# Kernel optimization log

Measured on AMD Instinct MI355X. Metric: run time of the kernel, lower is better.

## Reference

```python
"""Hybrid streaming encoder trunk (4 layers), one inference step for two request groups sharing weights.

Each layer: x += W_out(concat[shortconv_group, chunkband_attention_group, mlstm_group](RMSNorm(x) @ W_in));
            x += squared_relu(RMSNorm(x) @ W_up) @ W_down.
The mixing width D_MODEL is split into three parallel head groups reading one combined projection:
  A short gated conv (D/4 channels), B chunk-band attention with QK-norm + clipped relative bias (D/2, 128-dim heads),
  C mLSTM matrix memory (D/4, 128-dim heads), chunkwise-parallel with exact per-token recurrence.

Inputs:
  x_prompt (BATCH, SEQ, D_MODEL), x_sample (DEC_BATCH, DEC_SEQ, D_MODEL)
  cache_att_k, cache_att_v (DEPTH, DEC_BATCH, min(BAND_PAST, PAST_LEN), ATT_HEADS, ATT_HEAD_DIM)  post-QK-norm K rows / V rows
  state_conv (DEPTH, DEC_BATCH, CONV_WIDTH-1, CONV_DIM)  last conv input rows (C*x_in)
  state_mlstm_c (DEPTH, DEC_BATCH, ML_HEADS, ML_HEAD_DIM, ML_HEAD_DIM)  stabilised sum_s w_s k_s v_s^T  (C transposed)
  state_mlstm_n (DEPTH, DEC_BATCH, ML_HEADS, ML_HEAD_DIM), state_mlstm_m (DEPTH, DEC_BATCH, ML_HEADS)
  followed by the per-layer weights stacked along a leading DEPTH axis.
Output tuple:
  (y_prompt (BATCH, SEQ, D_MODEL), y_sample (DEC_BATCH, DEC_SEQ, D_MODEL),
   p_conv (DEPTH, BATCH, 2, CONV_DIM), p_k, p_v (DEPTH, BATCH, min(BAND_PAST, SEQ), ATT_HEADS, ATT_HEAD_DIM),
   p_c (DEPTH, BATCH, ML_HEADS, ML_HEAD_DIM, ML_HEAD_DIM), p_n (DEPTH, BATCH, ML_HEADS, ML_HEAD_DIM), p_m (DEPTH, BATCH, ML_HEADS),
   s_conv (DEPTH, DEC_BATCH, 2, CONV_DIM), s_k, s_v (DEPTH, DEC_BATCH, DEC_SEQ, ATT_HEADS, ATT_HEAD_DIM),
   s_c, s_n, s_m with leading dims (DEPTH, DEC_BATCH))
"""
import jax, jax.numpy as jnp
from jax import lax
import numpy as np

D_MODEL = 2048
BATCH = 4
SEQ = 8192
DEPTH = 4
DEC_BATCH = 8
DEC_SEQ = 32
PAST_LEN = 1024

CHUNK = 64
CONV_DIM = D_MODEL // 4
CONV_WIDTH = 3
ATT_HEAD_DIM = 128
ATT_DIM = D_MODEL // 2
ATT_HEADS = ATT_DIM // ATT_HEAD_DIM
BAND_CHUNKS = 8
BAND_PAST = BAND_CHUNKS * CHUNK
BAND_LEN = BAND_PAST + CHUNK
MAX_REL = 128
ML_HEAD_DIM = 128
ML_DIM = D_MODEL // 4
ML_HEADS = ML_DIM // ML_HEAD_DIM
D_FF = 4 * D_MODEL
EPS = 1e-6
NEG_INF = -1e30
IN_SPLITS = (CONV_DIM, CONV_DIM, CONV_DIM, ATT_DIM, ATT_DIM, ATT_DIM, ML_DIM, ML_DIM, ML_DIM, ML_DIM, ML_HEADS, ML_HEADS)
IN_DIM = sum(IN_SPLITS)


def rmsnorm(x, g):
    xf = x.astype(jnp.float32)
    y = xf * lax.rsqrt(jnp.mean(xf * xf, axis=-1, keepdims=True) + EPS)
    return (y * g.astype(jnp.float32)).astype(x.dtype)


def split_proj(proj):
    idx = [int(i) for i in np.cumsum(IN_SPLITS)[:-1]]
    return jnp.split(proj, idx, axis=-1)


def short_conv(xa, gate_b, gate_c, conv_w, buf):
    u = gate_c * xa
    u_ext = jnp.concatenate([buf.astype(u.dtype), u], axis=1)
    L = u.shape[1]
    y = sum(conv_w[j] * u_ext[:, j:j + L] for j in range(CONV_WIDTH))
    return gate_b * y, u_ext[:, -(CONV_WIDTH - 1):]


def band_attention(q, k, v, q_pos, k_pos, k_valid, rel_bias):
    s = jnp.einsum('bqhd,bkhd->bhqk', q, k).astype(jnp.float32) * (ATT_HEAD_DIM ** -0.5)
    rel = jnp.clip(q_pos[:, None] - k_pos[None, :], -MAX_REL, MAX_REL) + MAX_REL
    s = s + rel_bias.astype(jnp.float32)[:, rel][None]
    s = jnp.where(k_valid[None, None, None, :], s, NEG_INF)
    p = jax.nn.softmax(s, axis=-1)
    return jnp.einsum('bhqk,bkhd->bqhd', p.astype(v.dtype), v)


def prompt_attention(q, k, v, rel_bias):
    B, L = q.shape[0], q.shape[1]
    nc = L // CHUNK
    pad = ((0, 0), (BAND_PAST, 0), (0, 0), (0, 0))
    kp = jnp.pad(k, pad)
    vp = jnp.pad(v, pad)

    def one_chunk(c):
        start = c * CHUNK
        qc = lax.dynamic_slice_in_dim(q, start, CHUNK, axis=1)
        kb = lax.dynamic_slice_in_dim(kp, start, BAND_LEN, axis=1)
        vb = lax.dynamic_slice_in_dim(vp, start, BAND_LEN, axis=1)
        q_pos = start + jnp.arange(CHUNK)
        k_pos = start - BAND_PAST + jnp.arange(BAND_LEN)
        return band_attention(qc, kb, vb, q_pos, k_pos, k_pos >= 0, rel_bias)

    out = lax.map(one_chunk, jnp.arange(nc))
    return out.transpose(1, 0, 2, 3, 4).reshape(B, L, ATT_HEADS, ATT_HEAD_DIM)


def mlstm_chunk(state, q, k, v, log_i, log_f):
    c0, n0, m0 = state
    L = q.shape[2]
    b = jnp.cumsum(log_f, axis=-1)
    causal = jnp.tril(jnp.ones((L, L), dtype=bool))
    d = jnp.where(causal, b[..., :, None] - b[..., None, :] + log_i[..., None, :], -jnp.inf)
    inter = b + m0[..., None]
    m = jnp.maximum(inter, jnp.max(d, axis=-1))
    w_intra = jnp.exp(d - m[..., None])
    w_inter = jnp.exp(inter - m)
    s = jnp.einsum('bhtd,bhsd->bhts', q, k) * w_intra
    num = w_inter[..., None] * jnp.einsum('bhtd,bhde->bhte', q, c0) + jnp.einsum('bhts,bhse->bhte', s, v)
    den = w_inter * jnp.einsum('bhtd,bhd->bht', q, n0) + jnp.sum(s, axis=-1)
    h = num / jnp.maximum(jnp.abs(den), jnp.exp(-m))[..., None]
    b_last = b[..., -1]
    g = b_last[..., None] - b + log_i
    m_new = jnp.maximum(b_last + m0, jnp.max(g, axis=-1))
    w_state = jnp.exp(g - m_new[..., None])
    decay = jnp.exp(b_last + m0 - m_new)
    kw = k * w_state[..., None]
    c_new = decay[..., None, None] * c0 + jnp.einsum('bhsd,bhse->bhde', kw, v)
    n_new = decay[..., None] * n0 + jnp.sum(kw, axis=2)
    return (c_new, n_new, m_new), h


def mlstm_prompt(q, k, v, li, lf):
    B, L = q.shape[0], q.shape[1]
    nc = L // CHUNK

    def to_chunks4(a):
        return a.reshape(B, nc, CHUNK, ML_HEADS, ML_HEAD_DIM).transpose(1, 0, 3, 2, 4)

    def to_chunks3(a):
        return a.reshape(B, nc, CHUNK, ML_HEADS).transpose(1, 0, 3, 2)

    init = (jnp.zeros((B, ML_HEADS, ML_HEAD_DIM, ML_HEAD_DIM), jnp.float32),
            jnp.zeros((B, ML_HEADS, ML_HEAD_DIM), jnp.float32),
            jnp.zeros((B, ML_HEADS), jnp.float32))

    def step(carry, xs):
        return mlstm_chunk(carry, *xs)

    xs = (to_chunks4(q), to_chunks4(k), to_chunks4(v), to_chunks3(li), to_chunks3(lf))
    final, h = lax.scan(step, init, xs)
    h = h.transpose(1, 0, 3, 2, 4).reshape(B, L, ML_HEADS, ML_HEAD_DIM)
    return h, final


def mlstm_sample(q, k, v, li, lf, state):
    st = tuple(a.astype(jnp.float32) for a in state)
    new_state, h = mlstm_chunk(st, q.transpose(0, 2, 1, 3), k.transpose(0, 2, 1, 3), v.transpose(0, 2, 1, 3),
                               li.transpose(0, 2, 1), lf.transpose(0, 2, 1))
    return h.transpose(0, 2, 1, 3), new_state


def trunk_layer(x, conv_buf, past_k, past_v, ml_state, norm_mix_g, w_in, conv_w, q_norm_g, k_norm_g, rel_bias,
                b_igate, b_fgate, mlstm_norm_g, w_out, norm_mlp_g, w_up, w_down):
    B, L, _ = x.shape
    h = rmsnorm(x, norm_mix_g)
    xa, gb, gc, q, k, v, mq, mk, mv, mo, ig, fg = split_proj(h @ w_in)
    ya, conv_new = short_conv(xa, gb, gc, conv_w, conv_buf)
    q = rmsnorm(q.reshape(B, L, ATT_HEADS, ATT_HEAD_DIM), q_norm_g)
    k = rmsnorm(k.reshape(B, L, ATT_HEADS, ATT_HEAD_DIM), k_norm_g)
    v = v.reshape(B, L, ATT_HEADS, ATT_HEAD_DIM)
    if past_k is None:
        att = prompt_attention(q, k, v, rel_bias)
        keep = min(BAND_PAST, L)
        k_rows, v_rows = k[:, L - keep:], v[:, L - keep:]
    else:
        lc = past_k.shape[1]
        kb = jnp.concatenate([past_k.astype(k.dtype), k], axis=1)
        vb = jnp.concatenate([past_v.astype(v.dtype), v], axis=1)
        k_pos = jnp.arange(-lc, L)
        att = band_attention(q, kb, vb, jnp.arange(L), k_pos, jnp.ones((lc + L,), dtype=bool), rel_bias)
        k_rows, v_rows = k, v
    mq = mq.reshape(B, L, ML_HEADS, ML_HEAD_DIM).astype(jnp.float32)
    mk = mk.reshape(B, L, ML_HEADS, ML_HEAD_DIM).astype(jnp.float32) * (ML_HEAD_DIM ** -0.5)
    mv = mv.reshape(B, L, ML_HEADS, ML_HEAD_DIM).astype(jnp.float32)
    li = (ig + b_igate).astype(jnp.float32)
    lf = jax.nn.log_sigmoid((fg + b_fgate).astype(jnp.float32))
    if ml_state is None:
        h_ml, ml_new = mlstm_prompt(mq, mk, mv, li, lf)
    else:
        h_ml, ml_new = mlstm_sample(mq, mk, mv, li, lf, ml_state)
    yc = rmsnorm(h_ml, mlstm_norm_g.reshape(ML_HEADS, ML_HEAD_DIM)).astype(x.dtype)
    yc = yc * jax.nn.sigmoid(mo).reshape(B, L, ML_HEADS, ML_HEAD_DIM)
    mixed = jnp.concatenate([ya, att.reshape(B, L, ATT_DIM), yc.reshape(B, L, ML_DIM)], axis=-1)
    x = x + mixed @ w_out
    h2 = rmsnorm(x, norm_mlp_g)
    x = x + jnp.square(jax.nn.relu(h2 @ w_up)) @ w_down
    return x, conv_new, k_rows, v_rows, ml_new


def setup_inputs(seed: int = 0) -> dict:
    key = jax.random.key(seed)
    ks = jax.random.split(key, 24)

    def nrm(k, shape, scale):
        return jax.random.normal(k, shape, jnp.float32) * scale

    att_rows = min(BAND_PAST, PAST_LEN)
    return {
        "x_prompt": nrm(ks[0], (BATCH, SEQ, D_MODEL), 1.0),
        "x_sample": nrm(ks[1], (DEC_BATCH, DEC_SEQ, D_MODEL), 1.0),
        "cache_att_k": nrm(ks[2], (DEPTH, DEC_BATCH, att_rows, ATT_HEADS, ATT_HEAD_DIM), 1.0),
        "cache_att_v": nrm(ks[3], (DEPTH, DEC_BATCH, att_rows, ATT_HEADS, ATT_HEAD_DIM), 1.0),
        "state_conv": nrm(ks[4], (DEPTH, DEC_BATCH, CONV_WIDTH - 1, CONV_DIM), 1.0),
        "state_mlstm_c": nrm(ks[5], (DEPTH, DEC_BATCH, ML_HEADS, ML_HEAD_DIM, ML_HEAD_DIM), 0.5),
        "state_mlstm_n": nrm(ks[6], (DEPTH, DEC_BATCH, ML_HEADS, ML_HEAD_DIM), 0.5),
        "state_mlstm_m": nrm(ks[7], (DEPTH, DEC_BATCH, ML_HEADS), 1.0),
        "norm_mix_g": 1.0 + nrm(ks[8], (DEPTH, D_MODEL), 0.05),
        "w_in": nrm(ks[9], (DEPTH, D_MODEL, IN_DIM), D_MODEL ** -0.5),
        "conv_w": nrm(ks[10], (DEPTH, CONV_WIDTH, CONV_DIM), CONV_WIDTH ** -0.5),
        "q_norm_g": 1.0 + nrm(ks[11], (DEPTH, ATT_HEAD_DIM), 0.05),
        "k_norm_g": 1.0 + nrm(ks[12], (DEPTH, ATT_HEAD_DIM), 0.05),
        "rel_bias": nrm(ks[13], (DEPTH, ATT_HEADS, 2 * MAX_REL + 1), 0.2),
        "b_igate": nrm(ks[14], (DEPTH, ML_HEADS), 0.1),
        "b_fgate": jnp.linspace(3.0, 6.0, ML_HEADS, dtype=jnp.float32)[None, :] + nrm(ks[15], (DEPTH, ML_HEADS), 0.1),
        "mlstm_norm_g": 1.0 + nrm(ks[16], (DEPTH, ML_DIM), 0.05),
        "w_out": nrm(ks[17], (DEPTH, D_MODEL, D_MODEL), D_MODEL ** -0.5),
        "norm_mlp_g": 1.0 + nrm(ks[18], (DEPTH, D_MODEL), 0.05),
        "w_up": nrm(ks[19], (DEPTH, D_MODEL, D_FF), D_MODEL ** -0.5),
        "w_down": nrm(ks[20], (DEPTH, D_FF, D_MODEL), D_FF ** -0.5),
    }


def reference(x_prompt, x_sample, cache_att_k, cache_att_v, state_conv, state_mlstm_c, state_mlstm_n, state_mlstm_m,
              norm_mix_g, w_in, conv_w, q_norm_g, k_norm_g, rel_bias, b_igate, b_fgate, mlstm_norm_g, w_out,
              norm_mlp_g, w_up, w_down):
    yp, ys = x_prompt, x_sample
    pc, pk, pv, pcc, pn, pm = [], [], [], [], [], []
    sc, sk, sv, scc, sn, sm = [], [], [], [], [], []
    for l in range(DEPTH):
        params = (norm_mix_g[l], w_in[l], conv_w[l], q_norm_g[l], k_norm_g[l], rel_bias[l], b_igate[l], b_fgate[l],
                  mlstm_norm_g[l], w_out[l], norm_mlp_g[l], w_up[l], w_down[l])
        zero_buf = jnp.zeros((yp.shape[0], CONV_WIDTH - 1, CONV_DIM), yp.dtype)
        yp, cb, kr, vr, (c_, n_, m_) = trunk_layer(yp, zero_buf, None, None, None, *params)
        pc.append(cb); pk.append(kr); pv.append(vr); pcc.append(c_); pn.append(n_); pm.append(m_)
        ys, cb, kr, vr, (c_, n_, m_) = trunk_layer(ys, state_conv[l], cache_att_k[l], cache_att_v[l],
                                                   (state_mlstm_c[l], state_mlstm_n[l], state_mlstm_m[l]), *params)
        sc.append(cb); sk.append(kr); sv.append(vr); scc.append(c_); sn.append(n_); sm.append(m_)
    p_conv, p_k, p_v = jnp.stack(pc), jnp.stack(pk), jnp.stack(pv)
    p_c, p_n, p_m = jnp.stack(pcc), jnp.stack(pn), jnp.stack(pm)
    s_conv, s_k, s_v = jnp.stack(sc), jnp.stack(sk), jnp.stack(sv)
    s_c, s_n, s_m = jnp.stack(scc), jnp.stack(sn), jnp.stack(sm)
    return (yp, ys, p_conv, p_k, p_v, p_c, p_n, p_m, s_conv, s_k, s_v, s_c, s_n, s_m)
```

## Files before the change

### kernel.hip

```cpp
#include <hip/hip_runtime.h>
#include <cstdio>
#include <cstdint>

#ifndef MK_PER_PHASE
#define MK_PER_PHASE 0
#endif

#ifndef PH_EN
#define PH_EN 0x3ff
#endif
#ifndef PE_EN
#define PE_EN 0xf
#endif
#ifndef WGM_B
#define WGM_B 4
#endif
#ifndef WGM_F
#define WGM_F 4
#endif
#ifndef WGM_H
#define WGM_H 4
#endif
#ifndef WGM_I
#define WGM_I 4
#endif
#ifndef PH_DUP
#define PH_DUP 0
#endif
#define LAS __attribute__((address_space(3)))
#define GAS __attribute__((address_space(1)))
typedef unsigned short bf16;
typedef short bf16x8 __attribute__((ext_vector_type(8)));
typedef short s16x4 __attribute__((ext_vector_type(4)));
typedef float f32x2 __attribute__((ext_vector_type(2)));
typedef float f32x4 __attribute__((ext_vector_type(4)));
typedef float f32x16 __attribute__((ext_vector_type(16)));
typedef unsigned u32x2 __attribute__((ext_vector_type(2)));
typedef unsigned u32x4 __attribute__((ext_vector_type(4)));

constexpr int D = 2048, NB = 4, SEQ = 8192, DEPTH = 4, SBATCH = 8, SSEQ = 32;
constexpr int MP = NB * SEQ, MS = SBATCH * SSEQ, MR = MP + MS;
constexpr int NH = 8, HD = 128, MH = 4;
constexpr int NPROJ = 6656, IN_DIM = 6664, FF = 8192;
constexpr int C_XA = 0, C_GB = 512, C_GC = 1024, C_Q = 1536, C_K = 2560, C_V = 3584, C_MQ = 4608, C_MK = 5120, C_MV = 5632, C_MO = 6144;
constexpr int KEEP = 512;
constexpr int SKV_ROWS = 640;
constexpr float EPS = 1e-6f;
constexpr float LOG2E = 1.4426950408889634f;
constexpr int NGRP = SEQ / 256;

constexpr size_t O_YP = 0, O_YS = O_YP + (size_t)MP * D, O_PCONV = O_YS + (size_t)MS * D, O_PK = O_PCONV + (size_t)DEPTH * NB * 2 * 512,
                 O_PV = O_PK + (size_t)DEPTH * NB * KEEP * 1024, O_PC = O_PV + (size_t)DEPTH * NB * KEEP * 1024, O_PN = O_PC + (size_t)DEPTH * NB * MH * HD * HD,
                 O_PM = O_PN + (size_t)DEPTH * NB * MH * HD, O_SCONV = O_PM + (size_t)DEPTH * NB * MH, O_SK = O_SCONV + (size_t)DEPTH * SBATCH * 2 * 512,
                 O_SV = O_SK + (size_t)DEPTH * SBATCH * SSEQ * 1024, O_SC = O_SV + (size_t)DEPTH * SBATCH * SSEQ * 1024, O_SN = O_SC + (size_t)DEPTH * SBATCH * MH * HD * HD,
                 O_SM = O_SN + (size_t)DEPTH * SBATCH * MH * HD, O_END = O_SM + (size_t)DEPTH * SBATCH * MH;

constexpr size_t al256(size_t x) { return (x + 255) / 256 * 256; }
constexpr size_t WS_CTL = 0, CTL_BYTES = 1u << 20;
constexpr size_t WS_WIN = CTL_BYTES;
constexpr size_t WS_WOUT = WS_WIN + (size_t)NPROJ * D * 2;
constexpr size_t WS_WUP = WS_WOUT + (size_t)D * D * 2;
constexpr size_t WS_WDN = WS_WUP + (size_t)FF * D * 2;
constexpr size_t WS_H = WS_WDN + (size_t)D * FF * 2;
constexpr size_t WS_XB = WS_H + (size_t)MR * D * 2;
constexpr size_t WS_BIG = WS_XB + (size_t)MR * D * 2;
constexpr size_t BIG_BYTES = (size_t)MR * FF * 2;
constexpr size_t WS_CLOC = WS_BIG + al256((size_t)MR * NPROJ * 2);
constexpr size_t WS_C0 = WS_CLOC + (size_t)16 * NGRP * HD * HD * 4;
constexpr size_t WS_NLOC = WS_C0 + (size_t)16 * NGRP * HD * HD * 2;
constexpr size_t WS_N0 = WS_NLOC + (size_t)16 * NGRP * HD * 4;
constexpr size_t WS_MSC = WS_N0 + (size_t)16 * NGRP * HD * 4;
constexpr size_t WS_MIX_END = WS_MSC + (size_t)16 * NGRP * 4 * 4;
static_assert(WS_MIX_END <= WS_BIG + BIG_BYTES, "mLSTM scratch fits in the free top of BIG");
constexpr size_t WS_GATE = WS_BIG + BIG_BYTES;
constexpr size_t SKV_IMG = (size_t)SBATCH * SKV_ROWS * 1024 * 2;
constexpr size_t WS_SK = WS_GATE + (size_t)MR * 8 * 4;
constexpr size_t WS_SV = WS_SK + 2 * SKV_IMG;
constexpr size_t WS_RSTD = WS_SV + 2 * SKV_IMG;
constexpr size_t WS_PART = WS_RSTD + (size_t)MR * 4;
constexpr size_t WS_PARTS = WS_PART + (size_t)8 * MP * 4;
constexpr size_t WS_END = WS_PARTS + (size_t)32 * MS * 4;
static_assert(WS_END <= 1235000000ull, "workspace budget");

constexpr int RING_BYTES = 131072;
constexpr int MISC_OFF = RING_BYTES;
constexpr int SCR_OFF = MISC_OFF + 256;
constexpr int LDS_BYTES = 147456;
constexpr int NWAVES = 8, NTHREADS = 512;

__device__ __forceinline__ unsigned cvtpk(float lo, float hi) { unsigned r; asm volatile("v_cvt_pk_bf16_f32 %0, %1, %2" : "=v"(r) : "v"(lo), "v"(hi)); return r; }
__device__ __forceinline__ float bflo(unsigned w) { return __uint_as_float(w << 16); }
__device__ __forceinline__ float bfhi(unsigned w) { return __uint_as_float(w & 0xffff0000u); }
__device__ __forceinline__ float bf2f(bf16 b) { return __uint_as_float(((unsigned)b) << 16); }
__device__ __forceinline__ float shx(float v, int o, int lane) { return __int_as_float(__builtin_amdgcn_ds_bpermute((lane ^ o) << 2, __float_as_int(v))); }
__device__ __forceinline__ float shup(float v, int o, int lane) { const int s = lane - o; return __int_as_float(__builtin_amdgcn_ds_bpermute((s < 0 ? lane : s) << 2, __float_as_int(v))); }
__device__ __forceinline__ float wave_sum(float v, int lane) {
#pragma unroll
    for (int o = 1; o < 64; o <<= 1) v += shx(v, o, lane);
    return v;
}
__device__ __forceinline__ float fast_rsqrt(float x) { return __builtin_amdgcn_rsqf(x); }
__device__ __forceinline__ float fast_exp(float x) { return __builtin_amdgcn_exp2f(x * 1.4426950408889634f); }
__device__ __forceinline__ float fast_log(float x) { return __builtin_amdgcn_logf(x) * 0.6931471805599453f; }
__device__ __forceinline__ float opaque_zero() { float z; asm volatile("v_mov_b32 %0, 0" : "=v"(z)); return z; }
#define LDS_WAIT() asm volatile("s_waitcnt lgkmcnt(0)" ::: "memory")
#define VM_WAIT() asm volatile("s_waitcnt vmcnt(0)" ::: "memory")
#define SBAR() __builtin_amdgcn_sched_barrier(0)

namespace pg8 {
typedef unsigned short bf16_t;
constexpr int MP_ROWS = 32768;
constexpr int BM = 256, BK = 64, HALF = 128, HTB = HALF * BK * 2, STAGE_BYTES = 8 * HTB, NXCD = 8, WGM = 4;
__host__ __device__ __forceinline__ int lds_byte(int r, int c) { const int st = (r >> 4) * 2 + (c >> 5), rr = r & 15, cc = c & 31, ob = rr * 64 + cc * 2; return st * 1024 + (ob ^ (((ob >> 9) & 1) << 5)); }
__host__ __device__ __forceinline__ void stage_rc(int b, int& R, int& C) { const int st = b / 1024, sb = b % 1024, swz = sb ^ (((sb >> 9) & 1) << 5); R = (st >> 1) * 16 + swz / 64; C = (st & 1) * 32 + (swz % 64) / 2; }
__host__ __device__ __forceinline__ int perm32(int rho) { const int n = rho >> 4, i = rho & 15; return 8 * (i >> 2) + 4 * n + (i & 3); }
struct Unit { int pm, pn; };
struct Gemm { const bf16_t* A; const bf16_t* Bt; int M, N, K; };
struct StaticOrder {
    int nM, nN, nwg, G, c, wgm;
    __host__ __device__ void init(int M, int N, int G_, int c_, int wgm_ = WGM) { nM = M / BM; nN = N / BM; nwg = nM * nN; G = G_; c = c_; wgm = wgm_; }
    __host__ __device__ bool next(int i, Unit& u) const {
        const long L = (long)i * G + c; if (L >= nwg) return false;
        int wgid = (int)L; { const int q = nwg / NXCD, r = nwg % NXCD, xcd = wgid % NXCD, off = wgid / NXCD; wgid = (xcd < r ? xcd * (q + 1) : r * (q + 1) + (xcd - r) * q) + off; }
        const int nig = wgm * nN, gid = wgid / nig, fm = gid * wgm, gsz = (nM - fm) < wgm ? (nM - fm) : wgm;
        u.pm = fm + ((wgid % nig) % gsz); u.pn = (wgid % nig) / gsz; return true;
    }
    __device__ __forceinline__ void a_ready(const Unit&) const {}
    __device__ __forceinline__ void done(const Unit&) const {}
};
template <int ACT  > struct EpiBf16 {
    static constexpr bool PERM = true, AFTER_DRAIN = false;
    static constexpr bool RSL = true;
    bf16_t* O; int ldc; const float* rstd; LAS float* T; int npart;
    __device__ __forceinline__ void rs_fetch(const Unit& u, int tid, int par) const { if (rstd && tid < BM) {
        float v;
        if (npart) { float s = 0.f;
#pragma unroll
            for (int p = 0; p < 8; ++p) s += rstd[(size_t)p * MP_ROWS + u.pm * BM + tid];
            v = fast_rsqrt(s * (1.0f / 2048.0f) + 1e-6f); }
        else v = rstd[u.pm * BM + tid];
        (T + 2048 + par * BM)[tid] = v; } }
    __device__ __forceinline__ void operator()(const f32x4 (&acc)[2][2][4][2], const Unit& u, int wr, int wc, int fr, int fq, int par) const {
        const int row0 = u.pm * BM + wr * 64 + fr; const int col0 = u.pn * BM + wc * 32 + 8 * fq;
#pragma unroll
        for (int ai = 0; ai < 2; ++ai)
#pragma unroll
            for (int m = 0; m < 4; ++m) { bf16_t* rowp = O + (size_t)(row0 + ai * HALF + m * 16) * ldc + col0; const float rsv = rstd ? (T + 2048 + par * BM)[wr * 64 + fr + ai * HALF + m * 16] : 1.0f;
#pragma unroll
                for (int bj = 0; bj < 2; ++bj) { f32x4 v0 = acc[ai][bj][m][0] * rsv, v1 = acc[ai][bj][m][1] * rsv;
                    if (ACT == 1) {
#pragma unroll
                        for (int j = 0; j < 4; ++j) { const float a = fmaxf(v0[j], 0.f), b = fmaxf(v1[j], 0.f); v0[j] = a * a; v1[j] = b * b; } }
                    u32x4 w; w.x = cvtpk(v0[0], v0[1]); w.y = cvtpk(v0[2], v0[3]); w.z = cvtpk(v1[0], v1[1]); w.w = cvtpk(v1[2], v1[3]);
                    *(u32x4*)(rowp + bj * HALF) = w; } }
    }
};
struct EpiProj {
    static constexpr bool PERM = true, AFTER_DRAIN = false;
    static constexpr bool RSL = true;
    bf16_t* O; int ldc; const float* gq; const float* gk; LAS float* T; const float* rstd;
    __device__ __forceinline__ void rs_fetch(const Unit& u, int tid, int par) const { if (tid < BM) (T + 2048 + par * BM)[tid] = rstd[u.pm * BM + tid]; }
    __device__ __forceinline__ void operator()(const f32x4 (&acc)[2][2][4][2], const Unit& u, int wr, int wc, int fr, int fq, int par) const {
        const int row0 = u.pm * BM + wr * 64 + fr; const int col0 = u.pn * BM + wc * 32 + 8 * fq;
        const bool isqk = (u.pn >= 6) && (u.pn < 14);
        float rs[2][4];
#pragma unroll
        for (int ai = 0; ai < 2; ++ai)
#pragma unroll
            for (int m = 0; m < 4; ++m) rs[ai][m] = (T + 2048 + par * BM)[wr * 64 + fr + ai * HALF + m * 16];
        if (!isqk) {
#pragma unroll
            for (int ai = 0; ai < 2; ++ai)
#pragma unroll
                for (int m = 0; m < 4; ++m) { bf16_t* rowp = O + (size_t)(row0 + ai * HALF + m * 16) * ldc + col0;
#pragma unroll
                    for (int bj = 0; bj < 2; ++bj) { const f32x4 v0 = acc[ai][bj][m][0] * rs[ai][m], v1 = acc[ai][bj][m][1] * rs[ai][m];
                        u32x4 w; w.x = cvtpk(v0[0], v0[1]); w.y = cvtpk(v0[2], v0[3]); w.z = cvtpk(v1[0], v1[1]); w.w = cvtpk(v1[2], v1[3]);
                        *(u32x4*)(rowp + bj * HALF) = w; } }
            return;
        }
        const int lane = fr + 16 * fq;
        float ss[2][4][2];
#pragma unroll
        for (int ai = 0; ai < 2; ++ai)
#pragma unroll
            for (int m = 0; m < 4; ++m)
#pragma unroll
                for (int bj = 0; bj < 2; ++bj) { const f32x4 v0 = acc[ai][bj][m][0] * rs[ai][m], v1 = acc[ai][bj][m][1] * rs[ai][m];
                    float s = (v0[0] * v0[0] + v0[1] * v0[1]) + (v0[2] * v0[2] + v0[3] * v0[3]) + (v1[0] * v1[0] + v1[1] * v1[1]) + (v1[2] * v1[2] + v1[3] * v1[3]);
                    s += shx(s, 16, lane); s += shx(s, 32, lane); ss[ai][m][bj] = s; }
        if (fq == 0) {
#pragma unroll
            for (int ai = 0; ai < 2; ++ai)
#pragma unroll
                for (int m = 0; m < 4; ++m)
#pragma unroll
                    for (int bj = 0; bj < 2; ++bj) T[(ai * HALF + wr * 64 + m * 16 + fr) * 8 + bj * 4 + wc] = ss[ai][m][bj];
        }
        asm volatile("s_waitcnt lgkmcnt(0)" ::: "memory"); __builtin_amdgcn_s_barrier(); asm volatile("" ::: "memory");
        const float* gg = ((u.pn < 10) ? gq : gk) + wc * 32 + 8 * fq;
        const f32x4 g0 = *(const f32x4*)gg, g1 = *(const f32x4*)(gg + 4);
#pragma unroll
        for (int ai = 0; ai < 2; ++ai)
#pragma unroll
            for (int m = 0; m < 4; ++m) { bf16_t* rowp = O + (size_t)(row0 + ai * HALF + m * 16) * ldc + col0;
#pragma unroll
                for (int bj = 0; bj < 2; ++bj) { const f32x4 t = *(const LAS f32x4*)(T + (ai * HALF + wr * 64 + m * 16 + fr) * 8 + bj * 4);
                    const float rq = fast_rsqrt(((t[0] + t[1]) + (t[2] + t[3])) * (1.0f / 128.0f) + 1e-6f) * rs[ai][m];
                    const f32x4 v0 = acc[ai][bj][m][0] * rq * g0, v1 = acc[ai][bj][m][1] * rq * g1;
                    u32x4 w; w.x = cvtpk(v0[0], v0[1]); w.y = cvtpk(v0[2], v0[3]); w.z = cvtpk(v1[0], v1[1]); w.w = cvtpk(v1[2], v1[3]);
                    *(u32x4*)(rowp + bj * HALF) = w; } }
    }
};
struct EpiResAdd {
    static constexpr bool RSL = false;
    static constexpr bool PERM = true, AFTER_DRAIN = false;
    bf16_t* XB; float* Y; int ldc; bool fin; float* part; LAS float* T;
    __device__ __forceinline__ void operator()(const f32x4 (&acc)[2][2][4][2], const Unit& u, int wr, int wc, int fr, int fq, int) const {
        const int row0 = u.pm * BM + wr * 64 + fr, col0 = u.pn * BM + wc * 32 + 8 * fq;
        float ss[2][4];
#pragma unroll
        for (int ai = 0; ai < 2; ++ai)
#pragma unroll
            for (int m = 0; m < 4; ++m) ss[ai][m] = 0.f;
        u32x4 r[2][4][2];
#pragma unroll
        for (int ai = 0; ai < 2; ++ai)
#pragma unroll
            for (int m = 0; m < 4; ++m)
#pragma unroll
                for (int bj = 0; bj < 2; ++bj) r[ai][m][bj] = *(const u32x4*)(XB + (size_t)(row0 + ai * HALF + m * 16) * ldc + col0 + bj * HALF);
#pragma unroll
        for (int ai = 0; ai < 2; ++ai)
#pragma unroll
            for (int m = 0; m < 4; ++m)
#pragma unroll
                for (int bj = 0; bj < 2; ++bj) { const u32x4 w = r[ai][m][bj]; const f32x4 a0 = acc[ai][bj][m][0], a1 = acc[ai][bj][m][1];
                    const f32x4 v0 = (f32x4){bflo(w.x) + a0[0], bfhi(w.x) + a0[1], bflo(w.y) + a0[2], bfhi(w.y) + a0[3]}, v1 = (f32x4){bflo(w.z) + a1[0], bfhi(w.z) + a1[1], bflo(w.w) + a1[2], bfhi(w.w) + a1[3]};
                    const size_t off = (size_t)(row0 + ai * HALF + m * 16) * ldc + col0 + bj * HALF;
                    ss[ai][m] += (v0[0] * v0[0] + v0[1] * v0[1]) + (v0[2] * v0[2] + v0[3] * v0[3]) + (v1[0] * v1[0] + v1[1] * v1[1]) + (v1[2] * v1[2] + v1[3] * v1[3]);
                    if (fin) { *(f32x4*)(Y + off) = v0; *(f32x4*)(Y + off + 4) = v1; }
                    else { u32x4 o; o.x = cvtpk(v0[0], v0[1]); o.y = cvtpk(v0[2], v0[3]); o.z = cvtpk(v1[0], v1[1]); o.w = cvtpk(v1[2], v1[3]); *(u32x4*)(XB + off) = o; } }
        if (part) {
            const int lane = fr + 16 * fq;
#pragma unroll
            for (int ai = 0; ai < 2; ++ai)
#pragma unroll
                for (int m = 0; m < 4; ++m) { float s = ss[ai][m]; s += shx(s, 16, lane); s += shx(s, 32, lane);
                    if (fq == 0) T[(ai * HALF + wr * 64 + m * 16 + fr) * 4 + wc] = s; }
            asm volatile("s_waitcnt lgkmcnt(0)" ::: "memory"); __builtin_amdgcn_s_barrier(); asm volatile("" ::: "memory");
            const int tid = (wr * 4 + wc) * 64 + lane;
            if (tid < BM) { const f32x4 t = *(const LAS f32x4*)(T + tid * 4); part[(size_t)u.pn * MP_ROWS + u.pm * BM + tid] = (t[0] + t[1]) + (t[2] + t[3]); }
        }
    }
};

template <class Epi, class Sched, bool ALIGN_EPI = false, bool SP2 = false>
__device__ __forceinline__ void gemm_phase(LAS unsigned char* lds, const Gemm g, const Sched& S, const Epi& E, const int wave_) {
    int ln_; asm volatile("v_mbcnt_lo_u32_b32 %0, -1, 0\n\tv_mbcnt_hi_u32_b32 %0, -1, %0" : "=v"(ln_)); const int tid = wave_ * 64 + ln_;
    const int wid = __builtin_amdgcn_readfirstlane(tid >> 6), lane = tid & 63, wr = wid >> 2, wc = wid & 3, fr = lane & 15, fq = lane >> 4;
    const int K = g.K, nt = K / BK;
    unsigned voffA[2], voffB[2];
#pragma unroll
    for (int i = 0; i < 2; ++i) { int R, C; stage_rc(tid * 16 + i * 8192, R, C); const int Rb = Epi::PERM ? ((R & ~31) + perm32(R & 31)) : R;
        voffA[i] = (unsigned)(R * K + C) * 2u; voffB[i] = (unsigned)(Rb * K + C) * 2u; }
    const size_t kstep = (size_t)(BK * 2);
    const size_t hstep = (size_t)HALF * K * 2;
    const size_t tstep = 2 * hstep;
    const unsigned ldsw = (unsigned)wid * 1024u;
    const int aoff = lds_byte(wr * 64 + fr, fq * 8), boff = lds_byte(wc * 32 + fr, fq * 8);
#define PG8_SA(b, h) (((b) * 2 + (h)) * HTB)
#define PG8_SB(b, h) ((4 + (b) * 2 + (h)) * HTB)
#define PG8_STAGE(bufoff, gbase, voff) do { _Pragma("unroll") for (int _i = 0; _i < 2; ++_i) \
        __builtin_amdgcn_global_load_lds((const unsigned*)((const char*)(gbase) + (voff)[_i]), (LAS unsigned*)(lds + (bufoff) + ldsw + _i * 8192), 16, 0, 0); } while (0)
#define PG8_LDA(dst, b, h) do { _Pragma("unroll") for (int m = 0; m < 4; ++m) _Pragma("unroll") for (int k = 0; k < 2; ++k) dst[m][k] = *(const LAS bf16x8*)(lds + PG8_SA(b, h) + aoff + m * 2048 + k * 1024); } while (0)
#define PG8_LDB(dst, b, h) do { _Pragma("unroll") for (int n = 0; n < 2; ++n) _Pragma("unroll") for (int k = 0; k < 2; ++k) dst[n][k] = *(const LAS bf16x8*)(lds + PG8_SB(b, h) + boff + n * 2048 + k * 1024); } while (0)
#define PG8_MMA(ai, bj, At, Bt) do { __builtin_amdgcn_s_setprio(1); _Pragma("unroll") for (int m = 0; m < 4; ++m) _Pragma("unroll") for (int n = 0; n < 2; ++n) _Pragma("unroll") for (int k = 0; k < 2; ++k) \
        acc[ai][bj][m][n] = __builtin_amdgcn_mfma_f32_16x16x32_bf16(Bt[n][k], At[m][k], acc[ai][bj][m][n], 0, 0, 0); __builtin_amdgcn_s_setprio(0); } while (0)
#define PG8_WAIT_V(n) asm volatile("s_waitcnt vmcnt(" #n ")" ::: "memory")
#define PG8_WAIT_L(n) asm volatile("s_waitcnt lgkmcnt(" #n ")" ::: "memory")
#define PG8_BAR __builtin_amdgcn_s_barrier()
#define PG8_SCHED __builtin_amdgcn_sched_barrier(0)
    Unit cur, nxt; int ui = 0;
    if (!S.next(0, cur)) return;
    f32x4 acc[2][2][4][2];
    { const float z = opaque_zero();
#pragma unroll
    for (int a = 0; a < 2; ++a)
#pragma unroll
        for (int b = 0; b < 2; ++b)
#pragma unroll
            for (int m = 0; m < 4; ++m)
#pragma unroll
                for (int n = 0; n < 2; ++n) acc[a][b][m][n] = (f32x4){z, z, z, z}; }
    bf16x8 At[4][2], B0[2][2], B1[2][2];
    const char* cA = (const char*)g.A + (size_t)cur.pm * tstep; const char* cB = (const char*)g.Bt + (size_t)cur.pn * tstep;
    S.a_ready(cur);
    if constexpr (Epi::RSL) E.rs_fetch(cur, tid, 0);
    if constexpr (SP2) {
        PG8_STAGE(PG8_SB(0, 0), cB, voffB); PG8_STAGE(PG8_SB(0, 1), cB + hstep, voffB); PG8_STAGE(PG8_SA(0, 0), cA, voffA); PG8_STAGE(PG8_SA(0, 1), cA + hstep, voffA);
        if (wr == 1) PG8_BAR;
        PG8_WAIT_V(2); PG8_BAR;
        PG8_STAGE(PG8_SB(1, 0), cB + kstep, voffB); PG8_STAGE(PG8_SA(1, 0), cA + kstep, voffA); PG8_STAGE(PG8_SB(1, 1), cB + hstep + kstep, voffB);
        PG8_WAIT_V(6); PG8_BAR;
    } else {
        PG8_STAGE(PG8_SB(0, 0), cB, voffB); PG8_STAGE(PG8_SA(0, 0), cA, voffA); PG8_STAGE(PG8_SB(0, 1), cB + hstep, voffB); PG8_STAGE(PG8_SA(0, 1), cA + hstep, voffA);
        if (wr == 1) PG8_BAR;
        PG8_WAIT_V(4); PG8_BAR;
        PG8_STAGE(PG8_SB(1, 0), cB + kstep, voffB); PG8_STAGE(PG8_SA(1, 0), cA + kstep, voffA); PG8_STAGE(PG8_SB(1, 1), cB + hstep + kstep, voffB);
        PG8_WAIT_V(6); PG8_BAR;
    }
    for (;;) {
        const bool has_next = S.next(ui + 1, nxt);
        const char* nA = has_next ? (const char*)g.A + (size_t)nxt.pm * tstep : cA; const char* nB = has_next ? (const char*)g.Bt + (size_t)nxt.pn * tstep : cB;
        for (int t = 0; t < nt; t += 2) {
            const bool last = (t == nt - 2);
            const char* a1 = cA + (size_t)(t + 1) * kstep;
            const char* a2 = last ? nA : cA + (size_t)(t + 2) * kstep; const char* b2 = last ? nB : cB + (size_t)(t + 2) * kstep;
            const char* a3 = a2 + kstep; const char* b3 = b2 + kstep;
            if (last && has_next) S.a_ready(nxt);
            if constexpr (SP2) {
            PG8_LDB(B0, 0, 0); PG8_LDB(B1, 0, 1); PG8_SCHED; PG8_LDA(At, 0, 0); PG8_STAGE(PG8_SA(1, 1), a1 + hstep, voffA);
            PG8_WAIT_V(8); PG8_WAIT_L(0); PG8_BAR; PG8_MMA(0, 0, At, B0); PG8_MMA(0, 1, At, B1); PG8_BAR; PG8_SCHED;
            PG8_LDA(At, 0, 1); PG8_STAGE(PG8_SB(0, 0), b2, voffB); PG8_STAGE(PG8_SB(0, 1), b2 + hstep, voffB); PG8_STAGE(PG8_SA(0, 0), a2, voffA);
            PG8_WAIT_V(8); PG8_WAIT_L(0); PG8_BAR; PG8_MMA(1, 0, At, B0); PG8_MMA(1, 1, At, B1); PG8_BAR; PG8_SCHED;
            PG8_LDB(B0, 1, 0); PG8_LDB(B1, 1, 1); PG8_SCHED; PG8_LDA(At, 1, 0); PG8_STAGE(PG8_SA(0, 1), a2 + hstep, voffA);
            PG8_WAIT_V(8); PG8_WAIT_L(0); PG8_BAR; PG8_MMA(0, 0, At, B0); PG8_MMA(0, 1, At, B1); PG8_BAR; PG8_SCHED;
            PG8_LDA(At, 1, 1); PG8_STAGE(PG8_SB(1, 0), b3, voffB); PG8_STAGE(PG8_SB(1, 1), b3 + hstep, voffB); PG8_STAGE(PG8_SA(1, 0), a3, voffA);
            PG8_WAIT_V(8); PG8_WAIT_L(0); PG8_BAR; PG8_MMA(1, 0, At, B0); PG8_MMA(1, 1, At, B1); PG8_BAR; PG8_SCHED;
            } else {
            PG8_LDB(B0, 0, 0); PG8_SCHED; PG8_LDA(At, 0, 0); PG8_STAGE(PG8_SA(1, 1), a1 + hstep, voffA);
            PG8_WAIT_L(8); PG8_BAR; PG8_WAIT_L(0); PG8_MMA(0, 0, At, B0); PG8_BAR; PG8_SCHED;
            PG8_LDB(B1, 0, 1); PG8_STAGE(PG8_SB(0, 0), b2, voffB);
            PG8_BAR; PG8_WAIT_L(0); PG8_MMA(0, 1, At, B1); PG8_BAR;
            PG8_LDA(At, 0, 1); PG8_STAGE(PG8_SA(0, 0), a2, voffA);
            PG8_BAR; PG8_WAIT_L(0); PG8_MMA(1, 0, At, B0); PG8_BAR; PG8_SCHED;
            PG8_STAGE(PG8_SB(0, 1), b2 + hstep, voffB);
            PG8_WAIT_V(6); PG8_BAR; PG8_MMA(1, 1, At, B1); PG8_BAR;
            PG8_LDB(B0, 1, 0); PG8_SCHED; PG8_LDA(At, 1, 0); PG8_STAGE(PG8_SA(0, 1), a2 + hstep, voffA);
            PG8_WAIT_L(8); PG8_BAR; PG8_WAIT_L(0); PG8_MMA(0, 0, At, B0); PG8_BAR; PG8_SCHED;
            PG8_LDB(B1, 1, 1); PG8_STAGE(PG8_SB(1, 0), b3, voffB);
            PG8_BAR; PG8_WAIT_L(0); PG8_MMA(0, 1, At, B1); PG8_BAR;
            PG8_LDA(At, 1, 1); PG8_STAGE(PG8_SA(1, 0), a3, voffA);
            PG8_BAR; PG8_WAIT_L(0); PG8_MMA(1, 0, At, B0); PG8_BAR; PG8_SCHED;
            PG8_STAGE(PG8_SB(1, 1), b3 + hstep, voffB);
            PG8_WAIT_V(6); PG8_BAR; PG8_MMA(1, 1, At, B1); PG8_BAR;
            }
        }
        if constexpr (ALIGN_EPI) { if (wr == 0) PG8_BAR; }
        if constexpr (!Epi::AFTER_DRAIN) { E(acc, cur, wr, wc, fr, fq, ui & 1); S.done(cur); if constexpr (Epi::RSL) { if (has_next) E.rs_fetch(nxt, tid, (ui + 1) & 1); } }
        if (!has_next) break;
        { const float z = opaque_zero();
#pragma unroll
        for (int a = 0; a < 2; ++a)
#pragma unroll
            for (int b = 0; b < 2; ++b)
#pragma unroll
                for (int m = 0; m < 4; ++m)
#pragma unroll
                    for (int n = 0; n < 2; ++n) acc[a][b][m][n] = (f32x4){z, z, z, z}; }
        cur = nxt; cA = nA; cB = nB; ++ui;
        if constexpr (ALIGN_EPI) { if (wr == 1) PG8_BAR; }
    }
    PG8_WAIT_V(0);
    if constexpr (!ALIGN_EPI) { if (wr == 0) PG8_BAR; }
    PG8_BAR;
#undef PG8_SA
#undef PG8_SB
#undef PG8_STAGE
#undef PG8_LDA
#undef PG8_LDB
#undef PG8_MMA
#undef PG8_WAIT_V
#undef PG8_WAIT_L
#undef PG8_BAR
#undef PG8_SCHED
}
}

struct SEpiBf16 { bf16* O; int ldc; int act; const float* rstd;
    __device__ __forceinline__ void operator()(int row, int col, f32x4 s0, f32x4 s1, int) const {
        { const float r_ = rstd[row]; s0 = s0 * r_; s1 = s1 * r_; }
        if (act) {
#pragma unroll
            for (int j = 0; j < 4; ++j) { const float a = fmaxf(s0[j], 0.f), b = fmaxf(s1[j], 0.f); s0[j] = a * a; s1[j] = b * b; } }
        u32x4 w; w.x = cvtpk(s0[0], s0[1]); w.y = cvtpk(s0[2], s0[3]); w.z = cvtpk(s1[0], s1[1]); w.w = cvtpk(s1[2], s1[3]);
        *(u32x4*)(O + (size_t)row * ldc + col) = w; } };
struct SEpiResAdd { bf16* XB; float* Y; int ldc; bool fin; float* parts;
    __device__ __forceinline__ void operator()(int row, int col, f32x4 s0, f32x4 s1, int lane) const {
        const size_t off = (size_t)row * ldc + col; const u32x4 w = *(const u32x4*)(XB + off);
        const f32x4 v0 = (f32x4){bflo(w.x) + s0[0], bfhi(w.x) + s0[1], bflo(w.y) + s0[2], bfhi(w.y) + s0[3]}, v1 = (f32x4){bflo(w.z) + s1[0], bfhi(w.z) + s1[1], bflo(w.w) + s1[2], bfhi(w.w) + s1[3]};
        if (parts) { float s = (v0[0] * v0[0] + v0[1] * v0[1]) + (v0[2] * v0[2] + v0[3] * v0[3]) + (v1[0] * v1[0] + v1[1] * v1[1]) + (v1[2] * v1[2] + v1[3] * v1[3]);
            s += shx(s, 1, lane); s += shx(s, 2, lane); s += shx(s, 4, lane);
            if ((lane & 7) == 0) parts[(size_t)(col >> 6) * 256 + row] = s; }
        if (fin) { *(f32x4*)(Y + off) = v0; *(f32x4*)(Y + off + 4) = v1; }
        else { u32x4 o; o.x = cvtpk(v0[0], v0[1]); o.y = cvtpk(v0[2], v0[3]); o.z = cvtpk(v1[0], v1[1]); o.w = cvtpk(v1[2], v1[3]); *(u32x4*)(XB + off) = o; } } };
template <class Epi>
__device__ __forceinline__ void sample_gemm(LAS unsigned char* lds, int wave, int vcu, int G, const bf16* __restrict__ A, const bf16* __restrict__ Bt, int N, int K, const Epi& E) {
    int ln_; asm volatile("v_mbcnt_lo_u32_b32 %0, -1, 0\n\tv_mbcnt_hi_u32_b32 %0, -1, %0" : "=v"(ln_)); const int tid = wave * 64 + ln_;
    const int lane = tid & 63, fr = lane & 15, fq = lane >> 4;
    const int ntiles = 4 * (N >> 6), kslice = K >> 3, kb = wave * kslice;
    LAS float* red = (LAS float*)lds;
    for (int t = vcu; t < ntiles; t += G) {
        const int rt = t & 3, ct = t >> 2;
        f32x4 acc[4][4];
        { const float z = opaque_zero();
#pragma unroll
          for (int m = 0; m < 4; ++m)
#pragma unroll
              for (int n = 0; n < 4; ++n) acc[m][n] = (f32x4){z, z, z, z}; }
        const bf16* ap = A + (size_t)(rt * 64 + fr) * K + kb + 8 * fq;
        const bf16* bp = Bt + (size_t)(ct * 64 + fr) * K + kb + 8 * fq;
        const size_t r16 = (size_t)16 * K;
#pragma unroll 4
        for (int k = 0; k < kslice; k += 64) {
            bf16x8 a0[4], a1[4], b0[4], b1[4];
#pragma unroll
            for (int m = 0; m < 4; ++m) { a0[m] = *(const bf16x8*)(ap + m * r16 + k); a1[m] = *(const bf16x8*)(ap + m * r16 + k + 32); }
#pragma unroll
            for (int n = 0; n < 4; ++n) { b0[n] = *(const bf16x8*)(bp + n * r16 + k); b1[n] = *(const bf16x8*)(bp + n * r16 + k + 32); }
#pragma unroll
            for (int m = 0; m < 4; ++m)
#pragma unroll
                for (int n = 0; n < 4; ++n) { acc[m][n] = __builtin_amdgcn_mfma_f32_16x16x32_bf16(a0[m], b0[n], acc[m][n], 0, 0, 0);
                                              acc[m][n] = __builtin_amdgcn_mfma_f32_16x16x32_bf16(a1[m], b1[n], acc[m][n], 0, 0, 0); }
        }
        __syncthreads();
#pragma unroll
        for (int m = 0; m < 4; ++m)
#pragma unroll
            for (int n = 0; n < 4; ++n)
#pragma unroll
                for (int j = 0; j < 4; ++j) red[wave * 4096 + (16 * m + 4 * fq + j) * 64 + 16 * n + fr] = acc[m][n][j];
        __syncthreads();
        const int row = tid >> 3, col = (tid & 7) * 8;
        f32x4 s0 = *(const LAS f32x4*)(red + row * 64 + col), s1 = *(const LAS f32x4*)(red + row * 64 + col + 4);
#pragma unroll
        for (int w = 1; w < 8; ++w) { s0 = s0 + *(const LAS f32x4*)(red + w * 4096 + row * 64 + col); s1 = s1 + *(const LAS f32x4*)(red + w * 4096 + row * 64 + col + 4); }
        E(rt * 64 + row, ct * 64 + col, s0, s1, lane);
    }
    __syncthreads();
}

#define XB_TMO      128
#define XB_XCNT(j)  (256  + 64 * (j))
#define XB_XSUB(j)  (1280 + 64 * (j))
#define XB_XGEN(j)  (2304 + 64 * (j))
#define XB_TOP      3328
#define XB_TOPGEN   3392
#define XCD_BAR_WORDS 3456
#define XB_SPIN_CAP (1u << 18)
__device__ __forceinline__ unsigned xb_ld(unsigned* p)              { return __hip_atomic_load(p, __ATOMIC_RELAXED, __HIP_MEMORY_SCOPE_AGENT); }
__device__ __forceinline__ unsigned xb_add(unsigned* p, unsigned v) { return __hip_atomic_fetch_add(p, v, __ATOMIC_RELAXED, __HIP_MEMORY_SCOPE_AGENT); }
__device__ __forceinline__ unsigned xb_xcc_id() { return (unsigned)__builtin_amdgcn_s_getreg((3 << 11) | 20) & 0xFu; }
#define XB_SPIN(cond, bar) do { unsigned _sp = 0; while (cond) { __builtin_amdgcn_s_sleep(1); \
    if ((++_sp & 255u) == 0u) { if (xb_ld(&(bar)[XB_TMO])) break; if (_sp > XB_SPIN_CAP) { atomicAdd(&(bar)[XB_TMO], 1u); break; } } } } while (0)
struct XcdBarrier { unsigned* bar; unsigned x; volatile LAS unsigned* st; };
__device__ __forceinline__ XcdBarrier xcd_barrier_post(unsigned* bar, volatile LAS unsigned* st, bool leader) {
    XcdBarrier b; b.bar = bar; b.x = xb_xcc_id(); b.st = st;
    if (leader) (void)xb_add(&bar[XB_XCNT(b.x)], 1u);
    return b;
}
__device__ __forceinline__ void xcd_barrier_complete(unsigned* bar, unsigned x, unsigned& nloc, unsigned& nx) {
    const unsigned G = gridDim.x * gridDim.y * gridDim.z;
    unsigned sum, cnt, mine, sp = 0u;
    for (;;) {
        sum = 0u; cnt = 0u; mine = 0u;
#pragma unroll
        for (unsigned j = 0; j < 16; ++j) { const unsigned c = xb_ld(&bar[XB_XCNT(j)]); sum += c; cnt += (c > 0u) ? 1u : 0u; mine = (j == x) ? c : mine; }
        if (sum == G) break;
        __builtin_amdgcn_s_sleep(1);
        if ((++sp & 255u) == 0u) { if (xb_ld(&bar[XB_TMO])) break; if (sp > XB_SPIN_CAP) { atomicAdd(&bar[XB_TMO], 1u); break; } }
    }
    nloc = mine > 0u ? mine : 1u; nx = cnt > 0u ? cnt : 1u;
}
__device__ __noinline__ void xcd_barrier(unsigned* bar_, unsigned x_, volatile LAS unsigned* st_, int wave_) {
    XcdBarrier b; b.bar = bar_; b.x = x_; b.st = st_;
    int ln_; asm volatile("v_mbcnt_lo_u32_b32 %0, -1, 0\n\tv_mbcnt_hi_u32_b32 %0, -1, %0" : "=v"(ln_)); const bool leader_ = (wave_ == 0) && (ln_ == 0);
    asm volatile("s_waitcnt vmcnt(0)" ::: "memory");
    __syncthreads();
    if (leader_) {
        unsigned* bar = b.bar;
        __builtin_amdgcn_s_waitcnt(0);
        unsigned nloc = b.st[0], nx = b.st[1];
        if (nloc == 0u) { xcd_barrier_complete(bar, b.x, nloc, nx); b.st[0] = nloc; b.st[1] = nx; }
        const unsigned old = xb_add(&bar[XB_XSUB(b.x)], 1u);
        const unsigned gen = old / nloc;
        if (old + 1u == (gen + 1u) * nloc) {
            __builtin_amdgcn_fence(__ATOMIC_RELEASE, "agent");
            asm volatile("s_waitcnt vmcnt(0)" ::: "memory");
            const unsigned og = xb_add(&bar[XB_TOP], 1u);
            const unsigned tg = og / nx;
            if (og + 1u == (tg + 1u) * nx) xb_add(&bar[XB_TOPGEN], 1u);
            else XB_SPIN(xb_ld(&bar[XB_TOPGEN]) == tg, bar);
            __builtin_amdgcn_fence(__ATOMIC_ACQUIRE, "agent");
            xb_add(&bar[XB_XGEN(b.x)], 1u);
            asm volatile("s_waitcnt vmcnt(0)" ::: "memory");
        } else {
            XB_SPIN(xb_ld(&bar[XB_XGEN(b.x)]) == gen, bar);
            __builtin_amdgcn_fence(__ATOMIC_ACQUIRE, "agent");
            asm volatile("s_waitcnt vmcnt(0)" ::: "memory");
        }
    }
    __syncthreads();
}

#define KSWZ(row, colB) ((row) * 256 + ((colB) ^ (((row) & 7) << 4)))
__device__ __forceinline__ int crow(int r, int hi) { return (r & 3) + 8 * (r >> 2) + 4 * hi; }
__device__ __forceinline__ int v_st(int k, int c) { const int kk = (k & ~0xC) | ((k & 4) << 1) | ((k & 8) >> 1); return ((kk >> 3) * 4 + (c >> 5)) * 512 + ((kk & 7) * 32 + (c & 31)) * 2; }
__device__ __forceinline__ int v_rd_base(int lane) { return ((lane & 3) << 3) | (((lane >> 2) & 3) << 6) | (((lane >> 4) & 1) << 5) | (((lane >> 5) & 1) << 8); }
constexpr int v_rd_off(int d0, int ks, int half) { return d0 * 512 + ks * 4096 + half * 2048; }
template <int OFF> __device__ __forceinline__ s16x4 tr_read(int vb) {
    s16x4 r; asm volatile("ds_read_b64_tr_b16 %0, %1 offset:%2" : "=&v"(r) : "v"(vb), "i"(OFF) : "memory"); return r;
}
#define PKLH(L, H) (bf16x8){L[0], L[1], L[2], L[3], H[0], H[1], H[2], H[3]}
template <int D0> __device__ __forceinline__ void pv_one(f32x16& od, int vb, bf16x8 pa0, bf16x8 pa1, bf16x8 pa2, bf16x8 pa3) {
    const s16x4 l0 = tr_read<v_rd_off(D0, 0, 0)>(vb), h0 = tr_read<v_rd_off(D0, 0, 1)>(vb), l1 = tr_read<v_rd_off(D0, 1, 0)>(vb), h1 = tr_read<v_rd_off(D0, 1, 1)>(vb);
    const s16x4 l2 = tr_read<v_rd_off(D0, 2, 0)>(vb), h2 = tr_read<v_rd_off(D0, 2, 1)>(vb), l3 = tr_read<v_rd_off(D0, 3, 0)>(vb), h3 = tr_read<v_rd_off(D0, 3, 1)>(vb);
    asm volatile("s_waitcnt lgkmcnt(0)" ::: "memory"); SBAR();
    od = __builtin_amdgcn_mfma_f32_32x32x16_bf16(pa0, PKLH(l0, h0), od, 0, 0, 0);
    od = __builtin_amdgcn_mfma_f32_32x32x16_bf16(pa1, PKLH(l1, h1), od, 0, 0, 0);
    od = __builtin_amdgcn_mfma_f32_32x32x16_bf16(pa2, PKLH(l2, h2), od, 0, 0, 0);
    od = __builtin_amdgcn_mfma_f32_32x32x16_bf16(pa3, PKLH(l3, h3), od, 0, 0, 0);
}
__device__ __forceinline__ void pv_d0(f32x16* o, int vb, bf16x8 pa0, bf16x8 pa1, bf16x8 pa2, bf16x8 pa3) {
    pv_one<0>(o[0], vb, pa0, pa1, pa2, pa3); pv_one<1>(o[1], vb, pa0, pa1, pa2, pa3); pv_one<2>(o[2], vb, pa0, pa1, pa2, pa3); pv_one<3>(o[3], vb, pa0, pa1, pa2, pa3);
}
template <int D0, int KS> __device__ __forceinline__ bf16x8 tr_frag(int vb) {
    const s16x4 l = tr_read<v_rd_off(D0, KS, 0)>(vb), h = tr_read<v_rd_off(D0, KS, 1)>(vb);
    return PKLH(l, h);
}
__device__ __forceinline__ void qkt(f32x16& p0, f32x16& p1, int Ks  , const bf16x8* qr, int r32, int hi) {
    p0 = f32x16{}; p1 = f32x16{};
#pragma unroll
    for (int d0 = 0; d0 < 8; ++d0) { const int cb = (d0 * 16 + hi * 8) * 2;
        const bf16x8 b0 = *(const LAS bf16x8*)(uintptr_t)(unsigned)(Ks + KSWZ(r32, cb));
        const bf16x8 b1 = *(const LAS bf16x8*)(uintptr_t)(unsigned)(Ks + KSWZ(32 + r32, cb));
        p0 = __builtin_amdgcn_mfma_f32_32x32x16_bf16(b0, qr[d0], p0, 0, 0, 0);
        p1 = __builtin_amdgcn_mfma_f32_32x32x16_bf16(b1, qr[d0], p1, 0, 0, 0); }
}
#define PK4(P, BASE, OUT) do { unsigned a0 = cvtpk(P[BASE + 0], P[BASE + 1]), a1 = cvtpk(P[BASE + 2], P[BASE + 3]);   \
    unsigned b0 = cvtpk(P[BASE + 4], P[BASE + 5]), b1 = cvtpk(P[BASE + 6], P[BASE + 7]);                              \
    auto r0 = __builtin_amdgcn_permlane32_swap(a0, b0, false, false); auto r1 = __builtin_amdgcn_permlane32_swap(a1, b1, false, false); \
    u32x4 w = {r0[0], r1[0], r0[1], r1[1]}; OUT = *reinterpret_cast<bf16x8*>(&w); } while (0)
__device__ __forceinline__ float half_swap_add(float v) { auto rr = __builtin_amdgcn_permlane32_swap(__float_as_uint(v), __float_as_uint(v), false, false); return __uint_as_float(rr[0]) + __uint_as_float(rr[1]); }
__device__ __forceinline__ float half_swap_max(float v) { auto rr = __builtin_amdgcn_permlane32_swap(__float_as_uint(v), __float_as_uint(v), false, false); return fmaxf(__uint_as_float(rr[0]), __uint_as_float(rr[1])); }

struct Args {
    const float* x_prompt; const float* x_sample; const float* cache_k; const float* cache_v; const float* state_conv; const float* state_c; const float* state_n; const float* state_m;
    const float* norm_mix_g; const float* w_in; const float* conv_w; const float* q_norm_g; const float* k_norm_g; const float* rel_bias; const float* b_igate; const float* b_fgate;
    const float* mlstm_norm_g; const float* w_out; const float* norm_mlp_g; const float* w_up; const float* w_down;
    float* out; unsigned char* ws; int ph_lo, ph_hi, rep, pad;
};
struct Ctx {
    LAS unsigned char* lds; int tid, lane, wave, G, vcu;
};
constexpr int NPH_LAYER = 8, NPHASES = DEPTH * NPH_LAYER;
__device__ __forceinline__ int hw_tid(int wave) { int ln; asm volatile("v_mbcnt_lo_u32_b32 %0, -1, 0\n\tv_mbcnt_hi_u32_b32 %0, -1, %0" : "=v"(ln)); return wave * 64 + ln; }
__device__ __forceinline__ Ctx relaunder(const Ctx& c) { Ctx d = c; const int t = hw_tid(c.wave); d.tid = t; d.lane = t & 63; return d; }

__device__ __forceinline__ void transpose_item(const float* W, int K, int ldn, int nblk, bf16* WT, LAS float* scr, int item, int lane, const float* gain = nullptr) {
    const int kb = item / nblk, nb = item % nblk, k0 = 64 * kb, n0 = 32 * nb;
    const int c = lane & 7;
    f32x4 g0 = (f32x4){1.f, 1.f, 1.f, 1.f}, g1 = g0;
    if (gain) { g0 = *(const f32x4*)(gain + k0 + 8 * c); g1 = *(const f32x4*)(gain + k0 + 8 * c + 4); }
#pragma unroll 8
    for (int i = 0; i < 32; ++i) { const int kk = 2 * i + (lane >> 5); scr[kk * 33 + (lane & 31)] = W[(size_t)(k0 + kk) * ldn + n0 + (lane & 31)]; }
    LDS_WAIT(); asm volatile("" ::: "memory");
#pragma unroll
    for (int j = 0; j < 4; ++j) { const int n = (lane >> 3) + 8 * j; const LAS float* s = scr + (8 * c) * 33 + n;
        u32x4 o; o.x = cvtpk(s[0 * 33] * g0[0], s[1 * 33] * g0[1]); o.y = cvtpk(s[2 * 33] * g0[2], s[3 * 33] * g0[3]); o.z = cvtpk(s[4 * 33] * g1[0], s[5 * 33] * g1[1]); o.w = cvtpk(s[6 * 33] * g1[2], s[7 * 33] * g1[3]);
        *(GAS u32x4*)(WT + (size_t)(n0 + n) * K + k0 + 8 * c) = o; }
    LDS_WAIT(); asm volatile("" ::: "memory");
}
__device__ __forceinline__ void convert_weights(const Args& a, const Ctx& c, int l) {
    LAS float* scr = (LAS float*)(c.lds + c.wave * 16384);
    const int gw = c.vcu * NWAVES + c.wave, NGW = c.G * NWAVES;
    constexpr int I_IN = (D / 64) * (NPROJ / 32), I_OUT = (D / 64) * (D / 32), I_UP = (D / 64) * (FF / 32), I_DN = (FF / 64) * (D / 32), I_L = I_IN + I_OUT + I_UP + I_DN;
    for (int it = gw; it < I_L; it += NGW) {
        int r = it;
        if (r < I_IN) { transpose_item(a.w_in + (size_t)l * D * IN_DIM, D, IN_DIM, NPROJ / 32, (bf16*)(a.ws + WS_WIN), scr, r, c.lane, a.norm_mix_g + (size_t)l * D); continue; } r -= I_IN;
        if (r < I_OUT) { transpose_item(a.w_out + (size_t)l * D * D, D, D, D / 32, (bf16*)(a.ws + WS_WOUT), scr, r, c.lane); continue; } r -= I_OUT;
        if (r < I_UP) { transpose_item(a.w_up + (size_t)l * D * FF, D, FF, FF / 32, (bf16*)(a.ws + WS_WUP), scr, r, c.lane, a.norm_mlp_g + (size_t)l * D); continue; } r -= I_UP;
        transpose_item(a.w_down + (size_t)l * FF * D, FF, D, D / 32, (bf16*)(a.ws + WS_WDN), scr, r, c.lane);
    }
}

__device__ __forceinline__ void build_kv_image(const Args& a, int w, int nw, int tid, int l) {
    bf16* SK = (bf16*)(a.ws + WS_SK + (size_t)(l & 1) * SKV_IMG); bf16* SV = (bf16*)(a.ws + WS_SV + (size_t)(l & 1) * SKV_IMG);
    const unsigned gt = (unsigned)w * NTHREADS + tid, NT = (unsigned)nw * NTHREADS;
    constexpr unsigned NCH = (unsigned)SBATCH * 512 * 1024 / 8;
    for (unsigned i = gt; i < 2 * NCH; i += NT) {
        const bool isv = i >= NCH; const unsigned j = isv ? i - NCH : i; const unsigned e = j * 8; const unsigned b = e / (512 * 1024); const unsigned rem = e % (512 * 1024);
        const float* src = (isv ? a.cache_v : a.cache_k) + ((size_t)(l * SBATCH + b) * 512 * 1024) + rem;
        const f32x4 x0 = *(const f32x4*)src, x1 = *(const f32x4*)(src + 4);
        u32x4 w4; w4.x = cvtpk(x0.x, x0.y); w4.y = cvtpk(x0.z, x0.w); w4.z = cvtpk(x1.x, x1.y); w4.w = cvtpk(x1.z, x1.w);
        *(u32x4*)((isv ? SV : SK) + (size_t)b * SKV_ROWS * 1024 + rem) = w4;
    }
    constexpr unsigned NZ = (unsigned)SBATCH * (SKV_ROWS - 544) * 1024 / 8;
    for (unsigned i = gt; i < 2 * NZ; i += NT) {
        const bool isv = i >= NZ; const unsigned j = isv ? i - NZ : i; const unsigned e = j * 8; const unsigned b = e / ((SKV_ROWS - 544) * 1024); const unsigned rem = e % ((SKV_ROWS - 544) * 1024);
        { const unsigned z = __float_as_uint(opaque_zero()); *(u32x4*)((isv ? SV : SK) + ((size_t)b * SKV_ROWS + 544) * 1024 + rem) = (u32x4){z, z, z, z}; }
    }
}
__device__ __forceinline__ float log_sigmoid(float x) { return fminf(x, 0.f) - fast_log(1.0f + fast_exp(-fabsf(x))); }
template <bool FIRST  >
__device__ __forceinline__ void phase_norm(const Args& a, const Ctx& c_in0, int l) {
    const Ctx c = relaunder(c_in0);
    bf16* XB = (bf16*)(a.ws + WS_XB); bf16* H = (bf16*)(a.ws + WS_H);
    const float* g = (FIRST ? a.norm_mix_g : a.norm_mlp_g) + (size_t)l * D;
    LAS float* Wg = (LAS float*)c.lds;
    if (FIRST) {
        convert_weights(a, c, l);
        __syncthreads();
        const float* wsrc = a.w_in + (size_t)l * D * IN_DIM + NPROJ;
        for (int idx = c.tid; idx < 8 * D; idx += NTHREADS) { const int k = idx >> 3, o = idx & 7; Wg[o * D + k] = wsrc[(size_t)k * IN_DIM + o]; }
        __syncthreads();
    }
    const int gw = c.vcu * NWAVES + c.wave, NGW = c.G * NWAVES;
    f32x4 gv[8];
#pragma unroll
    for (int j = 0; j < 8; ++j) gv[j] = *(const f32x4*)(g + 4 * c.lane + 256 * j);
    for (int row = gw; row < MR; row += NGW) {
        f32x4 v[8]; float s = 0.f;
        if (FIRST && l == 0) {
            const float* src = row < MP ? a.x_prompt + (size_t)row * D : a.x_sample + (size_t)(row - MP) * D;
#pragma unroll
            for (int j = 0; j < 8; ++j) v[j] = *(const f32x4*)(src + 4 * c.lane + 256 * j);
#pragma unroll
            for (int j = 0; j < 8; ++j) { u32x2 w; w.x = cvtpk(v[j].x, v[j].y); w.y = cvtpk(v[j].z, v[j].w); *(u32x2*)(XB + (size_t)row * D + 4 * c.lane + 256 * j) = w; }
        } else {
            u32x2 w[8];
#pragma unroll
            for (int j = 0; j < 8; ++j) w[j] = *(const u32x2*)(XB + (size_t)row * D + 4 * c.lane + 256 * j);
#pragma unroll
            for (int j = 0; j < 8; ++j) v[j] = (f32x4){bflo(w[j].x), bfhi(w[j].x), bflo(w[j].y), bfhi(w[j].y)};
        }
#pragma unroll
        for (int j = 0; j < 8; ++j) s += (v[j].x * v[j].x + v[j].y * v[j].y) + (v[j].z * v[j].z + v[j].w * v[j].w);
        const float rstd = fast_rsqrt(wave_sum(s, c.lane) * (1.f / D) + EPS);
        if (c.lane == 0) ((float*)(a.ws + WS_RSTD))[row] = rstd;
        if (FIRST) {
#pragma unroll
            for (int j = 0; j < 8; ++j) v[j] = v[j] * rstd * gv[j];
            float ga[8];
#pragma unroll
            for (int o = 0; o < 8; ++o) { float t = 0.f;
#pragma unroll
                for (int j = 0; j < 8; ++j) { const f32x4 w4 = *(const LAS f32x4*)(Wg + o * D + 4 * c.lane + 256 * j); t += (v[j].x * w4.x + v[j].y * w4.y) + (v[j].z * w4.z + v[j].w * w4.w); }
                ga[o] = wave_sum(t, c.lane); }
            float val = ga[0];
#pragma unroll
            for (int o = 1; o < 8; ++o) val = (c.lane == o) ? ga[o] : val;
            if (c.lane < 8) {
                float r;
                if (c.lane < 4) r = val + a.b_igate[l * MH + c.lane];
                else r = log_sigmoid(val + a.b_fgate[l * MH + c.lane - 4]);
                ((float*)(a.ws + WS_GATE))[(size_t)row * 8 + c.lane] = r;
            }
        }
    }
    if (FIRST && l == 0) build_kv_image(a, c.vcu, c.G, c.tid, 0);
}

__device__ __forceinline__ float scan256_sum(float v, int tid, int lane, int wave, LAS float* tot  ) {
#pragma unroll
    for (int o = 1; o < 64; o <<= 1) { const float t = shup(v, o, lane); if (lane >= o) v += t; }
    if (lane == 63) tot[wave] = v;
    __syncthreads();
    float off = 0.f;
#pragma unroll
    for (int w = 0; w < 3; ++w) off += (w < wave) ? tot[w] : 0.f;
    __syncthreads();
    return v + off;
}
__device__ __forceinline__ float scan256_max(float v, int tid, int lane, int wave, LAS float* tot) {
#pragma unroll
    for (int o = 1; o < 64; o <<= 1) { const float t = shup(v, o, lane); if (lane >= o) v = fmaxf(v, t); }
    if (lane == 63) tot[wave] = v;
    __syncthreads();
    float off = -3.0e38f;
#pragma unroll
    for (int w = 0; w < 3; ++w) off = (w < wave) ? fmaxf(off, tot[w]) : off;
    __syncthreads();
    return fmaxf(v, off);
}

__device__ __forceinline__ void m1_unit(const Args& a, const Ctx& c_in, int l, int unit) {
    const int g = unit & 31, bh = unit >> 5, b = bh >> 2, h = bh & 3;
    const bf16* PROJ = (const bf16*)(a.ws + WS_BIG);
    const float* GATE = (const float*)(a.ws + WS_GATE);
    Ctx c = c_in; { int t_ = c.tid; asm volatile("" : "+v"(t_)); c.tid = t_; c.lane = t_ & 63; }
    LAS float* scr = (LAS float*)(c.lds + SCR_OFF);
    LAS float* W_S = scr;
    LAS float* NACC = scr + 256;
    LAS float* TOT = scr + 384;
    LAS float* SCAL = scr + 392;
    const int row0 = b * SEQ + g * 256;
    __syncthreads();
    float li = 0.f, lf = 0.f;
    if (c.tid < 256) { li = GATE[(size_t)(row0 + c.tid) * 8 + h]; lf = GATE[(size_t)(row0 + c.tid) * 8 + 4 + h]; }
    const float bc = scan256_sum(lf, c.tid, c.lane, c.wave, TOT);
    const float as = li - bc;
    const float am = scan256_max(c.tid < 256 ? as : -3.0e38f, c.tid, c.lane, c.wave, TOT);
    if (c.tid == 255) { SCAL[0] = am; SCAL[1] = bc; }
    __syncthreads();
    const float amax = SCAL[0], blast = SCAL[1];
    if (c.tid < 256) W_S[c.tid] = fast_exp(as - amax);
    __syncthreads();
    const int sr = c.tid >> 4, sc = (c.tid & 15) * 8;
#pragma unroll
    for (int t = 0; t < 4; ++t)
#pragma unroll
        for (int hh = 0; hh < 2; ++hh) {
            const int rr = t * 64 + hh * 32 + sr; const size_t ro = (size_t)(row0 + rr) * NPROJ;
            const u32x4 kq = *(const u32x4*)(PROJ + ro + C_MK + h * HD + sc);
            const u32x4 vq = *(const u32x4*)(PROJ + ro + C_MV + h * HD + sc);
            const float w = W_S[rr] * 0.08838834764831845f;
            float kf[8] = {bflo(kq.x) * w, bfhi(kq.x) * w, bflo(kq.y) * w, bfhi(kq.y) * w, bflo(kq.z) * w, bfhi(kq.z) * w, bflo(kq.w) * w, bfhi(kq.w) * w};
            u32x4 kw; kw.x = cvtpk(kf[0], kf[1]); kw.y = cvtpk(kf[2], kf[3]); kw.z = cvtpk(kf[4], kf[5]); kw.w = cvtpk(kf[6], kf[7]);
            *(LAS u32x4*)(c.lds + t * 16384 + v_st(hh * 32 + sr, sc)) = kw;
            *(LAS u32x4*)(c.lds + 65536 + t * 16384 + v_st(hh * 32 + sr, sc)) = vq;
        }
    __syncthreads();
    if (c.tid < 128) {
        float s = 0.f;
        for (int k = 0; k < 256; ++k) s += bf2f(*(const LAS bf16*)(c.lds + (k >> 6) * 16384 + v_st(k & 63, c.tid)));
        NACC[c.tid] = s;
    }
    __syncthreads();
    const int Da = c.wave >> 1, Db0 = 2 * (c.wave & 1);
    f32x16 acc0 = f32x16{}, acc1 = f32x16{};
    const int vbk = (int)(uintptr_t)(c.lds) + v_rd_base(c.lane) + Da * 512;
    const int vbv = (int)(uintptr_t)(c.lds) + 65536 + v_rd_base(c.lane) + Db0 * 512;
#pragma unroll
    for (int t = 0; t < 4; ++t) {
        const int ak = vbk + t * 16384, av = vbv + t * 16384;
        const bf16x8 a0 = tr_frag<0, 0>(ak), a1 = tr_frag<0, 1>(ak), a2 = tr_frag<0, 2>(ak), a3 = tr_frag<0, 3>(ak);
        const bf16x8 b00 = tr_frag<0, 0>(av), b01 = tr_frag<0, 1>(av), b02 = tr_frag<0, 2>(av), b03 = tr_frag<0, 3>(av);
        const bf16x8 b10 = tr_frag<1, 0>(av), b11 = tr_frag<1, 1>(av), b12 = tr_frag<1, 2>(av), b13 = tr_frag<1, 3>(av);
        asm volatile("s_waitcnt lgkmcnt(0)" ::: "memory"); SBAR();
        acc0 = __builtin_amdgcn_mfma_f32_32x32x16_bf16(a0, b00, acc0, 0, 0, 0); acc1 = __builtin_amdgcn_mfma_f32_32x32x16_bf16(a0, b10, acc1, 0, 0, 0);
        acc0 = __builtin_amdgcn_mfma_f32_32x32x16_bf16(a1, b01, acc0, 0, 0, 0); acc1 = __builtin_amdgcn_mfma_f32_32x32x16_bf16(a1, b11, acc1, 0, 0, 0);
        acc0 = __builtin_amdgcn_mfma_f32_32x32x16_bf16(a2, b02, acc0, 0, 0, 0); acc1 = __builtin_amdgcn_mfma_f32_32x32x16_bf16(a2, b12, acc1, 0, 0, 0);
        acc0 = __builtin_amdgcn_mfma_f32_32x32x16_bf16(a3, b03, acc0, 0, 0, 0); acc1 = __builtin_amdgcn_mfma_f32_32x32x16_bf16(a3, b13, acc1, 0, 0, 0);
    }
    float* CL = (float*)(a.ws + WS_CLOC) + (size_t)unit * HD * HD;
    const int r32 = c.lane & 31, hi = c.lane >> 5;
#pragma unroll
    for (int r = 0; r < 16; ++r) { const int d = 32 * Da + crow(r, hi);
        CL[(size_t)d * HD + 32 * Db0 + r32] = acc0[r]; CL[(size_t)d * HD + 32 * (Db0 + 1) + r32] = acc1[r]; }
    if (c.tid < 128) ((float*)(a.ws + WS_NLOC))[(size_t)unit * HD + c.tid] = NACC[c.tid];
    if (c.tid == 0) { float* ms = (float*)(a.ws + WS_MSC) + (size_t)unit * 4; ms[0] = blast + amax; ms[1] = blast; }
}

template <bool WITH_QK>
__device__ __forceinline__ void phase_c(const Args& a, const Ctx& c_in0, int l) {
    const Ctx c = relaunder(c_in0);
    bf16* PROJ = (bf16*)(a.ws + WS_BIG); bf16* MIX = (bf16*)(a.ws + WS_H);
    for (int u = c.vcu; u < 16 * NGRP; u += c.G) m1_unit(a, c, l, u);
    const int gw = c.vcu * NWAVES + c.wave, NGW = c.G * NWAVES;
    if (WITH_QK) {
        const float* gq = a.q_norm_g + l * HD; const float* gk = a.k_norm_g + l * HD;
        const int gi = (16 * c.lane) & 127;
        f32x4 gqv[4], gkv[4];
#pragma unroll
        for (int j = 0; j < 4; ++j) { gqv[j] = *(const f32x4*)(gq + gi + 4 * j); gkv[j] = *(const f32x4*)(gk + gi + 4 * j); }
        bf16* SK = (bf16*)(a.ws + WS_SK + (size_t)(l & 1) * SKV_IMG); bf16* SV = (bf16*)(a.ws + WS_SV + (size_t)(l & 1) * SKV_IMG);
        constexpr int NIT = 2 * MS + NB * KEEP;
        for (int it = gw; it < NIT; it += NGW) {
            const bool samp = it < 2 * MS;
            const int row = samp ? MP + (it >> 1) : ((it - 2 * MS) / KEEP) * SEQ + (SEQ - KEEP) + ((it - 2 * MS) % KEEP);
            const int isk = samp ? (it & 1) : 1;
            bf16* p = PROJ + (size_t)row * NPROJ + (isk ? C_K : C_Q) + 16 * c.lane;
            const u32x4 w0 = *(const u32x4*)p, w1 = *(const u32x4*)(p + 8);
            float x[16] = {bflo(w0.x), bfhi(w0.x), bflo(w0.y), bfhi(w0.y), bflo(w0.z), bfhi(w0.z), bflo(w0.w), bfhi(w0.w),
                           bflo(w1.x), bfhi(w1.x), bflo(w1.y), bfhi(w1.y), bflo(w1.z), bfhi(w1.z), bflo(w1.w), bfhi(w1.w)};
            u32x4 o0 = w0, o1 = w1;
            if (samp) {
                float ss = 0.f;
#pragma unroll
                for (int i = 0; i < 16; ++i) ss += x[i] * x[i];
                ss += shx(ss, 1, c.lane); ss += shx(ss, 2, c.lane); ss += shx(ss, 4, c.lane);
                const float rstd = fast_rsqrt(ss * (1.f / HD) + EPS);
#pragma unroll
                for (int j = 0; j < 4; ++j) { const f32x4 gg = isk ? gkv[j] : gqv[j]; x[4 * j] *= rstd * gg.x; x[4 * j + 1] *= rstd * gg.y; x[4 * j + 2] *= rstd * gg.z; x[4 * j + 3] *= rstd * gg.w; }
                o0.x = cvtpk(x[0], x[1]); o0.y = cvtpk(x[2], x[3]); o0.z = cvtpk(x[4], x[5]); o0.w = cvtpk(x[6], x[7]);
                o1.x = cvtpk(x[8], x[9]); o1.y = cvtpk(x[10], x[11]); o1.z = cvtpk(x[12], x[13]); o1.w = cvtpk(x[14], x[15]);
                *(u32x4*)p = o0; *(u32x4*)(p + 8) = o1;
            }
            if (isk) {
                float* ok; float* ov; size_t imgoff = 0;
                if (!samp) { const int b = row / SEQ, t = row % SEQ; const size_t o = ((size_t)(l * NB + b) * KEEP + (t - (SEQ - KEEP))) * 1024 + 16 * c.lane; ok = a.out + O_PK + o; ov = a.out + O_PV + o; }
                else { const int sr = row - MP, b = sr / SSEQ, t = sr % SSEQ; const size_t o = ((size_t)(l * SBATCH + b) * SSEQ + t) * 1024 + 16 * c.lane; ok = a.out + O_SK + o; ov = a.out + O_SV + o;
                    imgoff = ((size_t)b * SKV_ROWS + 512 + t) * 1024 + 16 * c.lane; }
                const bf16* pv = PROJ + (size_t)row * NPROJ + C_V + 16 * c.lane;
                const u32x4 v0 = *(const u32x4*)pv, v1 = *(const u32x4*)(pv + 8);
#pragma unroll
                for (int j = 0; j < 4; ++j) *(f32x4*)(ok + 4 * j) = (f32x4){x[4 * j], x[4 * j + 1], x[4 * j + 2], x[4 * j + 3]};
                *(f32x4*)(ov + 0) = (f32x4){bflo(v0.x), bfhi(v0.x), bflo(v0.y), bfhi(v0.y)}; *(f32x4*)(ov + 4) = (f32x4){bflo(v0.z), bfhi(v0.z), bflo(v0.w), bfhi(v0.w)};
                *(f32x4*)(ov + 8) = (f32x4){bflo(v1.x), bfhi(v1.x), bflo(v1.y), bfhi(v1.y)}; *(f32x4*)(ov + 12) = (f32x4){bflo(v1.z), bfhi(v1.z), bflo(v1.w), bfhi(v1.w)};
                if (samp) { *(u32x4*)(SK + imgoff) = o0; *(u32x4*)(SK + imgoff + 8) = o1; *(u32x4*)(SV + imgoff) = v0; *(u32x4*)(SV + imgoff + 8) = v1; }
            }
        }
    }
    {
        const int ch = 8 * c.lane;
        float w0[8], w1[8], w2[8];
#pragma unroll
        for (int i = 0; i < 8; ++i) { w0[i] = a.conv_w[(size_t)(l * 3 + 0) * 512 + ch + i]; w1[i] = a.conv_w[(size_t)(l * 3 + 1) * 512 + ch + i]; w2[i] = a.conv_w[(size_t)(l * 3 + 2) * 512 + ch + i]; }
        constexpr int NSEG = SEQ / 32, NITEM = NB * NSEG + SBATCH;
        for (int it = gw; it < NITEM; it += NGW) {
            float u2[8], u1[8]; int rowb; bool samp = it >= NB * NSEG; int b, seg = 0;
            if (!samp) { b = it / NSEG; seg = it % NSEG; rowb = b * SEQ + seg * 32; } else { b = it - NB * NSEG; rowb = MP + b * SSEQ; }
#pragma unroll
            for (int i = 0; i < 8; ++i) { u2[i] = 0.f; u1[i] = 0.f; }
            if (samp) {
#pragma unroll
                for (int i = 0; i < 8; ++i) { u2[i] = a.state_conv[((size_t)(l * SBATCH + b) * 2 + 0) * 512 + ch + i]; u1[i] = a.state_conv[((size_t)(l * SBATCH + b) * 2 + 1) * 512 + ch + i]; }
            } else if (seg > 0) {
#pragma unroll
                for (int q = 0; q < 2; ++q) { const bf16* pr = PROJ + (size_t)(rowb - 2 + q) * NPROJ + ch;
                    const u32x4 xa = *(const u32x4*)(pr + C_XA), gc = *(const u32x4*)(pr + C_GC);
                    float* dst = q ? u1 : u2;
                    dst[0] = bflo(xa.x) * bflo(gc.x); dst[1] = bfhi(xa.x) * bfhi(gc.x); dst[2] = bflo(xa.y) * bflo(gc.y); dst[3] = bfhi(xa.y) * bfhi(gc.y);
                    dst[4] = bflo(xa.z) * bflo(gc.z); dst[5] = bfhi(xa.z) * bfhi(gc.z); dst[6] = bflo(xa.w) * bflo(gc.w); dst[7] = bfhi(xa.w) * bfhi(gc.w); }
            }
            for (int t0 = 0; t0 < 32; t0 += 4) {
                u32x4 xa4[4], gb4[4], gc4[4];
#pragma unroll
                for (int q = 0; q < 4; ++q) { const bf16* pr = PROJ + (size_t)(rowb + t0 + q) * NPROJ + ch; xa4[q] = *(const u32x4*)(pr + C_XA); gb4[q] = *(const u32x4*)(pr + C_GB); gc4[q] = *(const u32x4*)(pr + C_GC); }
#pragma unroll
                for (int q = 0; q < 4; ++q) { const int t = t0 + q;
                const u32x4 xa = xa4[q], gb = gb4[q], gc = gc4[q];
                float u0[8] = {bflo(xa.x) * bflo(gc.x), bfhi(xa.x) * bfhi(gc.x), bflo(xa.y) * bflo(gc.y), bfhi(xa.y) * bfhi(gc.y),
                               bflo(xa.z) * bflo(gc.z), bfhi(xa.z) * bfhi(gc.z), bflo(xa.w) * bflo(gc.w), bfhi(xa.w) * bfhi(gc.w)};
                float gbf[8] = {bflo(gb.x), bfhi(gb.x), bflo(gb.y), bfhi(gb.y), bflo(gb.z), bfhi(gb.z), bflo(gb.w), bfhi(gb.w)};
                float y[8];
#pragma unroll
                for (int i = 0; i < 8; ++i) { y[i] = gbf[i] * (w0[i] * u2[i] + w1[i] * u1[i] + w2[i] * u0[i]); u2[i] = u1[i]; u1[i] = u0[i]; }
                u32x4 o; o.x = cvtpk(y[0], y[1]); o.y = cvtpk(y[2], y[3]); o.z = cvtpk(y[4], y[5]); o.w = cvtpk(y[6], y[7]);
                *(u32x4*)(MIX + (size_t)(rowb + t) * D + ch) = o;
                }
            }
            float* oc = nullptr;
            if (samp) oc = a.out + O_SCONV + (size_t)(l * SBATCH + b) * 2 * 512 + ch;
            else if (seg == NSEG - 1) oc = a.out + O_PCONV + (size_t)(l * NB + b) * 2 * 512 + ch;
            if (oc) {
                *(f32x4*)(oc) = (f32x4){u2[0], u2[1], u2[2], u2[3]}; *(f32x4*)(oc + 4) = (f32x4){u2[4], u2[5], u2[6], u2[7]};
                *(f32x4*)(oc + 512) = (f32x4){u1[0], u1[1], u1[2], u1[3]}; *(f32x4*)(oc + 516) = (f32x4){u1[4], u1[5], u1[6], u1[7]};
            }
        }
    }
}

__device__ __forceinline__ void phase_d(const Args& a, const Ctx& c_in0, int l) {
    const Ctx c = relaunder(c_in0);
    const float* CL = (const float*)(a.ws + WS_CLOC); const float* NL = (const float*)(a.ws + WS_NLOC); float* MSC = (float*)(a.ws + WS_MSC);
    bf16* C0 = (bf16*)(a.ws + WS_C0); float* N0 = (float*)(a.ws + WS_N0);
    LAS float* DEC = (LAS float*)(c.lds + SCR_OFF);
    LAS float* WLO = DEC + 512;
    LAS float* MFIN = WLO + 512;
    LAS float* MLO = MFIN + 16;
    LAS float* BLA = MLO + 512;
    __syncthreads();
    { const int u = c.tid; MLO[u] = MSC[(size_t)u * 4 + 0]; BLA[u] = MSC[(size_t)u * 4 + 1]; }
    __syncthreads();
    if (c.tid < 16) { const int bh = c.tid; float m = 0.f;
        for (int g = 0; g < NGRP; ++g) { const size_t u = (size_t)bh * NGRP + g; const float mloc = MLO[u], blast = BLA[u];
            const float mn = fmaxf(blast + m, mloc); DEC[bh * NGRP + g] = fast_exp(blast + m - mn); WLO[bh * NGRP + g] = fast_exp(mloc - mn);
            if (c.vcu == 0) MSC[u * 4 + 2] = m;
            m = mn; }
        MFIN[bh] = m; }
    __syncthreads();
    const unsigned gt = (unsigned)c.vcu * NTHREADS + c.tid, NT = (unsigned)c.G * NTHREADS;
    constexpr unsigned PER = (unsigned)HD * HD + HD;
    for (unsigned i = gt; i < 16u * PER; i += NT) {
        const int bh = (int)(i / PER); const int e = (int)(i % PER); const bool isn = e >= HD * HD; const int en = e - HD * HD;
        const float* src = isn ? NL + (size_t)bh * NGRP * HD + en : CL + (size_t)bh * NGRP * HD * HD + e;
        const size_t sstep = isn ? HD : (size_t)HD * HD;
        float x[NGRP];
#pragma unroll
        for (int g = 0; g < NGRP; ++g) x[g] = src[(size_t)g * sstep];
        float C = 0.f;
#pragma unroll
        for (int g = 0; g < NGRP; ++g) {
            const size_t u = (size_t)bh * NGRP + g;
            if (isn) N0[u * HD + en] = C; else C0[u * HD * HD + e] = (bf16)(cvtpk(C, 0.f) & 0xffffu);
            C = DEC[bh * NGRP + g] * C + WLO[bh * NGRP + g] * x[g];
        }
        const int b = bh >> 2, h = bh & 3;
        if (isn) a.out[O_PN + ((size_t)(l * NB + b) * MH + h) * HD + en] = C;
        else a.out[O_PC + ((size_t)(l * NB + b) * MH + h) * HD * HD + e] = C;
        if (e == 0) a.out[O_PM + (size_t)(l * NB + b) * MH + h] = MFIN[bh];
    }
}

constexpr float ATT_C = 0.088388347648318440f * LOG2E;
constexpr float THR2 = 8.f * LOG2E;
struct DmaMap { unsigned k0, k1, v0, v1; };
__device__ __forceinline__ DmaMap dma_map(int lane, int wave, int LD) {
    DmaMap m; unsigned kk_[2], vv_[2];
#pragma unroll
    for (int i = 0; i < 2; ++i) { const int o = (wave + 8 * i) * 1024 + lane * 16;
        const int row = o >> 8, c16 = ((o >> 4) & 15) ^ (row & 7); kk_[i] = (unsigned)(row * LD + c16 * 8) * 2u;
        const int sub = o >> 9, kk = ((sub >> 2) << 3) | ((o >> 6) & 7), k = (kk & ~0xC) | ((kk & 4) << 1) | ((kk & 8) >> 1), cc = ((sub & 3) << 5) | ((o & 63) >> 1); vv_[i] = (unsigned)(k * LD + cc) * 2u; }
    m.k0 = kk_[0]; m.k1 = kk_[1]; m.v0 = vv_[0]; m.v1 = vv_[1]; return m;
}
__device__ __forceinline__ void glds16s(const void* sbase, unsigned voff, unsigned lds_dst) { unsigned keep;
    asm volatile("s_mov_b32 %0, m0\n\ts_mov_b32 m0, %3\n\ts_nop 0\n\tglobal_load_lds_dwordx4 %1, %2\n\ts_mov_b32 m0, %0" : "=&s"(keep) : "v"(voff), "s"(sbase), "s"(lds_dst) : "memory"); }
__device__ __forceinline__ void dma_fill(LAS unsigned char* lds, int slot, int wave, const bf16* Ta, unsigned a0, unsigned a1, const bf16* Tb, unsigned b0, unsigned b1) {
    const unsigned d = (unsigned)(uintptr_t)lds + (unsigned)(slot * 32768 + wave * 1024);
    glds16s(Ta, a0, d); glds16s(Ta, a1, d + 8192u); glds16s(Tb, b0, d + 16384u); glds16s(Tb, b1, d + 24576u);
}
#define RING_WAIT_BAR(N) do { asm volatile("s_waitcnt vmcnt(" #N ") lgkmcnt(0)" ::: "memory"); __builtin_amdgcn_s_barrier(); asm volatile("" ::: "memory"); } while (0)

#define ATT_SCORE_SOFTMAX(j, slotk)                                                                                                           \
    {   const int K_lds = ldsb + (slotk) * 16384;                                                                                              \
        f32x16 p0, p1; qkt(p0, p1, K_lds, qr, r32, hi);                                                                                       \
        const int Rl = R0 + r32 - 64 * (j);                                                                                                   \
        const int relmin = R0 - 64 * (j) - 63;                                                                                                \
        if (relmin >= 128) { const float bc = BR[0];                                                                                           \
            _Pragma("unroll") for (int r = 0; r < 16; ++r) { p0[r] = fmaf(p0[r], ATT_C, bc); p1[r] = fmaf(p1[r], ATT_C, bc); }                \
        } else {                                                                                                                               \
            const LAS float* bp = BR + (64 + 128 - Rl + 4 * hi);                                                                               \
            _Pragma("unroll") for (int r = 0; r < 16; ++r) { p0[r] = fmaf(p0[r], ATT_C, bp[(r & 3) + 8 * (r >> 2)]); p1[r] = fmaf(p1[r], ATT_C, bp[32 + (r & 3) + 8 * (r >> 2)]); } \
        }                                                                                                                                      \
        const int nvalid = kend - 64 * (j);                                                                                                    \
        if (nvalid < 64) {                                                                                                                     \
            _Pragma("unroll") for (int r = 0; r < 16; ++r) { const int kk = crow(r, hi); if (kk >= nvalid) p0[r] = -1e30f; if (kk + 32 >= nvalid) p1[r] = -1e30f; } \
        }                                                                                                                                      \
        float pmax = p0[0];                                                                                                                    \
        _Pragma("unroll") for (int r = 1; r < 16; ++r) pmax = fmaxf(pmax, p0[r]);                                                              \
        _Pragma("unroll") for (int r = 0; r < 16; ++r) pmax = fmaxf(pmax, p1[r]);                                                              \
        pmax = half_swap_max(pmax);                                                                                                            \
        if (!__all(pmax - m_reg <= THR2)) {                                                                                                    \
            const float mn = fmaxf(m_reg, pmax); const float alpha = __builtin_amdgcn_exp2f(m_reg - mn); m_reg = mn;                           \
            l_reg *= alpha;                                                                                                                    \
            if (hi == 0) al_l[r32] = alpha; asm volatile("s_waitcnt lgkmcnt(0)" ::: "memory");                                               \
            _Pragma("unroll") for (int r = 0; r < 16; ++r) { const float al = al_l[crow(r, hi)];                                               \
                _Pragma("unroll") for (int d = 0; d < 4; ++d) o[d][r] *= al; }                                                                 \
        }                                                                                                                                      \
        float ps = 0.f;                                                                                                                        \
        _Pragma("unroll") for (int r = 0; r < 16; ++r) { p0[r] = __builtin_amdgcn_exp2f(p0[r] - m_reg); p1[r] = __builtin_amdgcn_exp2f(p1[r] - m_reg); ps += p0[r] + p1[r]; } \
        l_reg += half_swap_add(ps);                                                                                                            \
        PK4(p0, 0, pa0); PK4(p0, 8, pa1); PK4(p1, 0, pa2); PK4(p1, 8, pa3);                                                                    \
    }
__device__ __forceinline__ void attn_unit(const Ctx& c, const bf16* __restrict__ Qb, int LDQ, int qrow, const bf16* __restrict__ Kh, const bf16* __restrict__ Vh, int LDK, int NT, int alo, int ahi, int kend,
                                          int R0  , const float* __restrict__ bias_g, bf16* __restrict__ Ob, int LDO, bool do_store) {
    int tid = c.tid; asm volatile("" : "+v"(tid));
    const int wid = c.wave, lane = tid & 63, r32 = lane & 31, hi = lane >> 5;
    const int ldsb = (int)(uintptr_t)c.lds;
    constexpr int VRING = 49152;
    LAS float* wsf = (LAS float*)(c.lds + 114688) + wid * 64; LAS float* li_l = wsf; LAS float* al_l = wsf + 32;
    LAS float* BR = (LAS float*)(c.lds + SCR_OFF);
    asm volatile("s_waitcnt vmcnt(0) lgkmcnt(0)" ::: "memory"); __builtin_amdgcn_s_barrier(); asm volatile("" ::: "memory");
    if (tid < 321) { const int i = tid - 64; BR[tid] = bias_g[256 - (i < 0 ? 0 : i)] * LOG2E; }
    const DmaMap dm = dma_map(lane, wid, LDK);
    const size_t tile_step = (size_t)64 * LDK;
    float m_reg = -1e30f, l_reg = 0.f; f32x16 o[4] = {f32x16{}, f32x16{}, f32x16{}, f32x16{}}; bf16x8 qr[8];
    { const bf16* Qw = Qb + (size_t)(qrow + r32) * LDQ + hi * 8;
#pragma unroll
      for (int d0 = 0; d0 < 8; ++d0) qr[d0] = *(const bf16x8*)(Qw + d0 * 16); }
    asm volatile("" ::: "memory");
    const unsigned dbase = (unsigned)ldsb + (unsigned)wid * 1024u;
#define ATT_FILL(kt_, vt_, sk_, sv_) do { const unsigned dk_ = dbase + (unsigned)(sk_) * 16384u, dv_ = dbase + VRING + (unsigned)(sv_) * 16384u; \
        glds16s(kt_, dm.k0, dk_); glds16s(kt_, dm.k1, dk_ + 8192u); glds16s(vt_, dm.v0, dv_); glds16s(vt_, dm.v1, dv_ + 8192u); } while (0)
    ATT_FILL(Kh, Vh, 0, 0);
    ATT_FILL(Kh + tile_step, Vh + tile_step, 1, 1);
    const bf16* kt = Kh + 2 * tile_step; const bf16* vt = Vh + 2 * tile_step;
    const bool skew = wid >= 4;
    bf16x8 pa0 = bf16x8{}, pa1 = bf16x8{}, pa2 = bf16x8{}, pa3 = bf16x8{};
    int sk = 0, sv = 0;
    for (int j = 0; j < NT; ++j) {
        if (j + 1 < NT) RING_WAIT_BAR(4); else RING_WAIT_BAR(0);
        if (j + 2 < NT) { const int fk = sk >= 1 ? sk - 1 : 2, fv = sv >= 2 ? sv - 2 : sv + 2; ATT_FILL(kt, vt, fk, fv); kt += tile_step; vt += tile_step; }
        const bool act = (j >= alo && j <= ahi);
        if (skew && (j - 1 >= alo && j - 1 <= ahi)) { const int svp = sv >= 1 ? sv - 1 : 3; pv_d0(o, ldsb + VRING + svp * 16384 + v_rd_base(lane), pa0, pa1, pa2, pa3); }
        if (act) { ATT_SCORE_SOFTMAX(j, sk); }
        if (!skew && act) pv_d0(o, ldsb + VRING + sv * 16384 + v_rd_base(lane), pa0, pa1, pa2, pa3);
        sk = sk == 2 ? 0 : sk + 1; sv = (sv + 1) & 3;
    }
    if (skew && (NT - 1 >= alo && NT - 1 <= ahi)) { const int svp = sv >= 1 ? sv - 1 : 3; pv_d0(o, ldsb + VRING + svp * 16384 + v_rd_base(lane), pa0, pa1, pa2, pa3); }
#undef ATT_FILL
    if (hi == 0) li_l[r32] = l_reg;
    RING_WAIT_BAR(0);
    const int ost = ldsb + wid * 8192;
#pragma unroll
    for (int r = 0; r < 16; ++r) { const int orow = crow(r, hi); const float rl = __builtin_amdgcn_rcpf(li_l[orow]);
#pragma unroll
        for (int d0 = 0; d0 < 4; ++d0) *(LAS bf16*)(uintptr_t)(unsigned)(ost + orow * 256 + (d0 * 32 + r32) * 2) = (bf16)(cvtpk(o[d0][r] * rl, 0.f) & 0xffffu); }
    asm volatile("s_waitcnt lgkmcnt(0)" ::: "memory");
    if (do_store) {
#pragma unroll
        for (int i = 0; i < 8; ++i) { const int ch = i * 64 + lane, row = ch >> 4, c16 = ch & 15;
            const u32x4 w = *(const LAS u32x4*)(uintptr_t)(unsigned)(ost + row * 256 + c16 * 16);
            *(u32x4*)(Ob + (size_t)(qrow + row) * LDO + c16 * 8) = w; }
    }
}
#undef ATT_SCORE_SOFTMAX

__device__ __forceinline__ void m3_unit(const Args& a, const Ctx& c, int l, int unit) {
    const int g = unit & 31, bh = unit >> 5, b = bh >> 2, h = bh & 3;
    const bf16* PROJ = (const bf16*)(a.ws + WS_BIG); bf16* MIX = (bf16*)(a.ws + WS_H);
    const float* GATE = (const float*)(a.ws + WS_GATE);
    int tid = c.tid; asm volatile("" : "+v"(tid));
    const int wid = c.wave, lane = tid & 63, r32 = lane & 31, hi = lane >> 5;
    LAS float* scr = (LAS float*)(c.lds + SCR_OFF);
    LAS float* A_S = scr;
    LAS float* M_T = scr + 256;
    LAS float* B_T = scr + 512;
    LAS float* N0L = scr + 768;
    LAS float* TOT = scr + 896;
    const int ldsb = (int)(uintptr_t)c.lds;
    LAS float* wsf = (LAS float*)(c.lds + 98304) + wid * 64;
    const int row0 = b * SEQ + g * 256;
    const float m0 = ((const float*)(a.ws + WS_MSC))[(size_t)unit * 4 + 2];
    asm volatile("s_waitcnt vmcnt(0) lgkmcnt(0)" ::: "memory"); __builtin_amdgcn_s_barrier(); asm volatile("" ::: "memory");
    const DmaMap dm = dma_map(lane, wid, NPROJ); const DmaMap dc = dma_map(lane, wid, HD);
    const bf16* kt = PROJ + (size_t)row0 * NPROJ + C_MK + h * HD; const bf16* vt = PROJ + (size_t)row0 * NPROJ + C_MV + h * HD;
    const bf16* C0 = (const bf16*)(a.ws + WS_C0) + (size_t)unit * HD * HD;
    const size_t tile_step = (size_t)64 * NPROJ;
    dma_fill(c.lds, 0, wid, kt, dm.k0, dm.k1, vt, dm.v0, dm.v1);
    dma_fill(c.lds, 1, wid, kt + tile_step, dm.k0, dm.k1, vt + tile_step, dm.v0, dm.v1);
    float li = 0.f, lf = 0.f;
    if (tid < 256) { li = GATE[(size_t)(row0 + tid) * 8 + h]; lf = GATE[(size_t)(row0 + tid) * 8 + 4 + h]; }
    if (tid < 128) N0L[tid] = ((const float*)(a.ws + WS_N0))[(size_t)unit * HD + tid];
    const float bc = scan256_sum(lf, tid, lane, wid, TOT);
    const float as = li - bc;
    const float cm = scan256_max(tid < 256 ? as : -3.0e38f, tid, lane, wid, TOT);
    if (tid < 256) { A_S[tid] = as; M_T[tid] = fmaxf(m0, cm); B_T[tid] = bc; }
    bf16x8 qr[8];
    const int trow = wid * 32 + r32;
    { const bf16* Qw = PROJ + (size_t)(row0 + trow) * NPROJ + C_MQ + h * HD + hi * 8;
#pragma unroll
      for (int d0 = 0; d0 < 8; ++d0) qr[d0] = *(const bf16x8*)(Qw + d0 * 16); }
    __syncthreads();
    const float Mt = M_T[trow];
    f32x16 o[4] = {f32x16{}, f32x16{}, f32x16{}, f32x16{}};
    float rowsum = 0.f, qn = 0.f;
    const float winter = fast_exp(m0 - Mt);
    const int ci = wid >> 1;
    int slot = 0;
#pragma unroll 1
    for (int j = 0; j < 4; ++j) {
        RING_WAIT_BAR(4);
        { const int fs = slot >= 1 ? slot - 1 : 2;
          if (j + 2 < 4) dma_fill(c.lds, fs, wid, kt + (size_t)(j + 2) * tile_step, dm.k0, dm.k1, vt + (size_t)(j + 2) * tile_step, dm.v0, dm.v1);
          else if (j == 2) dma_fill(c.lds, fs, wid, C0, dc.v0, dc.v1, C0 + 64 * HD, dc.v0, dc.v1); }
        const int S_lds = ldsb + slot * 32768;
        int r32l = r32; asm volatile("" : "+v"(r32l));
        if (j <= ci) {
            f32x16 p0, p1; qkt(p0, p1, S_lds, qr, r32l, hi);
#pragma unroll
            for (int r = 0; r < 16; ++r) { const int s0 = 64 * j + crow(r, hi), s1 = s0 + 32;
                const float w0 = (s0 <= trow) ? fast_exp(A_S[s0] - Mt) * 0.08838834764831845f : 0.f, w1 = (s1 <= trow) ? fast_exp(A_S[s1] - Mt) * 0.08838834764831845f : 0.f;
                p0[r] *= w0; p1[r] *= w1; rowsum += p0[r] + p1[r]; }
            bf16x8 pa0, pa1, pa2, pa3;
            PK4(p0, 0, pa0); PK4(p0, 8, pa1); PK4(p1, 0, pa2); PK4(p1, 8, pa3);
            pv_d0(o, S_lds + 16384 + v_rd_base(lane), pa0, pa1, pa2, pa3);
        }
        slot = slot == 2 ? 0 : slot + 1;
    }
    RING_WAIT_BAR(0);
    {
        const int S_lds = ldsb + slot * 32768;
#pragma unroll
        for (int hf = 0; hf < 2; ++hf) {
            bf16x8 qs[4];
#pragma unroll
            for (int dd = 0; dd < 4; ++dd) { const int d0 = hf * 4 + dd; const u32x4 w = *reinterpret_cast<const u32x4*>(&qr[d0]);
                float f[8] = {bflo(w.x), bfhi(w.x), bflo(w.y), bfhi(w.y), bflo(w.z), bfhi(w.z), bflo(w.w), bfhi(w.w)};
#pragma unroll
                for (int i = 0; i < 8; ++i) qn += f[i] * N0L[d0 * 16 + hi * 8 + i];
                u32x4 s; s.x = cvtpk(f[0] * winter, f[1] * winter); s.y = cvtpk(f[2] * winter, f[3] * winter); s.z = cvtpk(f[4] * winter, f[5] * winter); s.w = cvtpk(f[6] * winter, f[7] * winter);
                qs[dd] = *reinterpret_cast<bf16x8*>(&s); }
            pv_d0(o, S_lds + hf * 16384 + v_rd_base(lane), qs[0], qs[1], qs[2], qs[3]);
        }
    }
    rowsum = half_swap_add(rowsum);
    qn = half_swap_add(qn);
    const float den = winter * qn + rowsum;
    const float dfl = fast_exp(-(B_T[trow] + Mt));
    const float inv = 1.0f / fmaxf(fabsf(den), dfl);
    if (hi == 0) wsf[r32] = inv;
    asm volatile("s_waitcnt lgkmcnt(0)" ::: "memory");
#pragma unroll
    for (int r = 0; r < 16; ++r) { const float sc_ = wsf[crow(r, hi)];
#pragma unroll
        for (int d0 = 0; d0 < 4; ++d0) o[d0][r] *= sc_; }
    RING_WAIT_BAR(0);
    const int hst = ldsb + wid * 16384;
    { int le = lane; asm volatile("" : "+v"(le)); const int r32e = le & 31, hie = le >> 5;
#pragma unroll
    for (int r = 0; r < 16; ++r)
#pragma unroll
        for (int d0 = 0; d0 < 4; ++d0) *(LAS float*)(uintptr_t)(unsigned)(hst + crow(r, hie) * 512 + (d0 * 32 + r32e) * 4) = o[d0][r]; }
    asm volatile("s_waitcnt lgkmcnt(0)" ::: "memory");
    const float* gn = a.mlstm_norm_g + (size_t)l * 512 + h * HD;
    int le = lane; asm volatile("" : "+v"(le));
    u32x4 mo8[8];
#pragma unroll
    for (int i = 0; i < 8; ++i) { const int ch = i * 64 + le, row = ch >> 4, col = (ch & 15) * 8; mo8[i] = *(const u32x4*)(PROJ + (size_t)(row0 + wid * 32 + row) * NPROJ + C_MO + h * HD + col); }
#pragma unroll
    for (int i = 0; i < 8; ++i) { const int ch = i * 64 + le, row = ch >> 4, col = (ch & 15) * 8;
        const f32x4 a0 = *(const LAS f32x4*)(uintptr_t)(unsigned)(hst + row * 512 + col * 4), a1 = *(const LAS f32x4*)(uintptr_t)(unsigned)(hst + row * 512 + col * 4 + 16);
        float ss = (a0.x * a0.x + a0.y * a0.y) + (a0.z * a0.z + a0.w * a0.w) + (a1.x * a1.x + a1.y * a1.y) + (a1.z * a1.z + a1.w * a1.w);
        ss += shx(ss, 1, le); ss += shx(ss, 2, le); ss += shx(ss, 4, le); ss += shx(ss, 8, le);
        const float rstd = fast_rsqrt(ss * (1.f / HD) + EPS);
        const int orow = row0 + wid * 32 + row;
        const u32x4 mo = mo8[i];
        const f32x4 g0 = *(const f32x4*)(gn + col), g1 = *(const f32x4*)(gn + col + 4);
        float y[8] = {a0.x * g0.x, a0.y * g0.y, a0.z * g0.z, a0.w * g0.w, a1.x * g1.x, a1.y * g1.y, a1.z * g1.z, a1.w * g1.w};
        const float mf[8] = {bflo(mo.x), bfhi(mo.x), bflo(mo.y), bfhi(mo.y), bflo(mo.z), bfhi(mo.z), bflo(mo.w), bfhi(mo.w)};
#pragma unroll
        for (int k = 0; k < 8; ++k) y[k] = y[k] * rstd * (1.0f / (1.0f + fast_exp(-mf[k])));
        u32x4 w; w.x = cvtpk(y[0], y[1]); w.y = cvtpk(y[2], y[3]); w.z = cvtpk(y[4], y[5]); w.w = cvtpk(y[6], y[7]);
        *(u32x4*)(MIX + (size_t)orow * D + 1536 + h * HD + col) = w; }
}

__device__ __forceinline__ void ms_unit(const Args& a, const Ctx& c, int l, int unit) {
    const int b = unit >> 2, h = unit & 3; int tid = c.tid; asm volatile("" : "+v"(tid));
    const int lane = tid & 63, wid = c.wave;
    const bf16* PROJ = (const bf16*)(a.ws + WS_BIG); bf16* MIX = (bf16*)(a.ws + WS_H);
    const float* GATE = (const float*)(a.ws + WS_GATE);
    constexpr int P = 132;
    LAS float* Q = (LAS float*)c.lds;
    LAS float* Kk = Q + 32 * P;
    LAS float* V = Kk + 32 * P;
    LAS float* HB = V + 32 * P;
    LAS float* S = HB + 32 * P;
    LAS float* N0 = S + 32 * 33;
    LAS float* A_S = N0 + 128;
    LAS float* M_T = A_S + 32;
    LAS float* B_T = M_T + 32;
    LAS float* WST = B_T + 32;
    LAS float* DEN = WST + 32;
    LAS float* WIN = DEN + 32;
    LAS float* SC = WIN + 32;
    const int row0 = MP + b * SSEQ;
    const size_t sidx = (size_t)(l * SBATCH + b) * MH + h;
    const float* C0 = a.state_c + sidx * HD * HD;
    __syncthreads();
    for (int i = tid; i < 1536; i += NTHREADS) { const int which = i >> 9, r = (i >> 4) & 31, c8 = (i & 15) * 8;
        const u32x4 w = *(const u32x4*)(PROJ + (size_t)(row0 + r) * NPROJ + (which == 0 ? C_MQ : which == 1 ? C_MK : C_MV) + h * HD + c8);
        const float sc = which == 1 ? 0.08838834764831845f : 1.0f;
        LAS float* dst = (which == 0 ? Q : which == 1 ? Kk : V) + r * P + c8;
        *(LAS f32x4*)dst = (f32x4){bflo(w.x) * sc, bfhi(w.x) * sc, bflo(w.y) * sc, bfhi(w.y) * sc};
        *(LAS f32x4*)(dst + 4) = (f32x4){bflo(w.z) * sc, bfhi(w.z) * sc, bflo(w.w) * sc, bfhi(w.w) * sc}; }
    if (tid < 128) N0[tid] = a.state_n[sidx * HD + tid];
    if (wid == 0) {
        const int t = lane & 31; const float m0 = a.state_m[sidx];
        const float li = GATE[(size_t)(row0 + t) * 8 + h], lf = GATE[(size_t)(row0 + t) * 8 + 4 + h];
        float bc = lf;
#pragma unroll
        for (int o = 1; o < 32; o <<= 1) { const float x = shup(bc, o, lane); if ((lane & 31) >= o) bc += x; }
        const float as = li - bc; float cm = as;
#pragma unroll
        for (int o = 1; o < 32; o <<= 1) { const float x = shup(cm, o, lane); if ((lane & 31) >= o) cm = fmaxf(cm, x); }
        const float blast = __int_as_float(__builtin_amdgcn_ds_bpermute(31 << 2, __float_as_int(bc))), amax = __int_as_float(__builtin_amdgcn_ds_bpermute(31 << 2, __float_as_int(cm)));
        const float Mt = fmaxf(m0, cm), mnew = fmaxf(blast + m0, blast + amax);
        if (lane < 32) { A_S[t] = as; B_T[t] = bc; M_T[t] = Mt; WST[t] = fast_exp(blast + as - mnew); WIN[t] = fast_exp(m0 - Mt); }
        if (lane == 0) { SC[0] = m0; SC[1] = blast; SC[2] = mnew; SC[3] = fast_exp(blast + m0 - mnew); }
    }
    __syncthreads();
    for (int i = tid; i < 1024; i += NTHREADS) { const int t = i >> 5, s = i & 31; float d = 0.f;
        if (s <= t) {
#pragma unroll 8
            for (int k = 0; k < 128; k += 4) { const f32x4 q4 = *(const LAS f32x4*)(Q + t * P + k), k4 = *(const LAS f32x4*)(Kk + s * P + k); d += (q4.x * k4.x + q4.y * k4.y) + (q4.z * k4.z + q4.w * k4.w); }
            d *= fast_exp(A_S[s] - M_T[t]); }
        S[t * 33 + s] = d; }
    __syncthreads();
    if (tid < 32) { const int t = tid; float qn = 0.f, rs = 0.f;
        for (int k = 0; k < 128; ++k) qn += Q[t * P + k] * N0[k];
        for (int s = 0; s < 32; ++s) rs += S[t * 33 + s];
        const float den = WIN[t] * qn + rs; DEN[t] = 1.0f / fmaxf(fabsf(den), fast_exp(-(B_T[t] + M_T[t]))); }
    const int e = tid & 127, tg = tid >> 7;
    { float acc[8];
#pragma unroll
      for (int i = 0; i < 8; ++i) acc[i] = 0.f;
      for (int d0 = 0; d0 < 128; d0 += 16) { float cv[16];
#pragma unroll
          for (int j = 0; j < 16; ++j) cv[j] = C0[(size_t)(d0 + j) * HD + e];
#pragma unroll
          for (int j = 0; j < 16; j += 4)
#pragma unroll
              for (int i = 0; i < 8; ++i) { const f32x4 q4 = *(const LAS f32x4*)(Q + (tg * 8 + i) * P + d0 + j); acc[i] += (q4.x * cv[j] + q4.y * cv[j + 1]) + (q4.z * cv[j + 2] + q4.w * cv[j + 3]); } }
      __syncthreads();
#pragma unroll
      for (int i = 0; i < 8; ++i) { const int t = tg * 8 + i; float v = acc[i] * WIN[t];
          for (int s = 0; s <= t; ++s) v += S[t * 33 + s] * V[s * P + e];
          HB[t * P + e] = v * DEN[t]; } }
    __syncthreads();
    { const int t = tid >> 4, e0 = (tid & 15) * 8; float ss = 0.f;
      const f32x4 h0 = *(const LAS f32x4*)(HB + t * P + e0), h1 = *(const LAS f32x4*)(HB + t * P + e0 + 4);
      ss = (h0.x * h0.x + h0.y * h0.y) + (h0.z * h0.z + h0.w * h0.w) + (h1.x * h1.x + h1.y * h1.y) + (h1.z * h1.z + h1.w * h1.w);
      ss += shx(ss, 1, lane); ss += shx(ss, 2, lane); ss += shx(ss, 4, lane); ss += shx(ss, 8, lane);
      const float rstd = fast_rsqrt(ss * (1.f / HD) + EPS);
      const u32x4 mo = *(const u32x4*)(PROJ + (size_t)(row0 + t) * NPROJ + C_MO + h * HD + e0);
      const float* gn = a.mlstm_norm_g + (size_t)l * 512 + h * HD + e0;
      const f32x4 g0 = *(const f32x4*)gn, g1 = *(const f32x4*)(gn + 4);
      float y[8] = {h0.x * g0.x, h0.y * g0.y, h0.z * g0.z, h0.w * g0.w, h1.x * g1.x, h1.y * g1.y, h1.z * g1.z, h1.w * g1.w};
      const float mf[8] = {bflo(mo.x), bfhi(mo.x), bflo(mo.y), bfhi(mo.y), bflo(mo.z), bfhi(mo.z), bflo(mo.w), bfhi(mo.w)};
#pragma unroll
      for (int k = 0; k < 8; ++k) y[k] = y[k] * rstd * (1.0f / (1.0f + fast_exp(-mf[k])));
      u32x4 w; w.x = cvtpk(y[0], y[1]); w.y = cvtpk(y[2], y[3]); w.z = cvtpk(y[4], y[5]); w.w = cvtpk(y[6], y[7]);
      *(u32x4*)(MIX + (size_t)(row0 + t) * D + 1536 + h * HD + e0) = w; }
    { const float decay = SC[3]; const int dg = tg * 32; float acc[32];
#pragma unroll
      for (int i = 0; i < 32; ++i) acc[i] = C0[(size_t)(dg + i) * HD + e] * decay;
      for (int s = 0; s < 32; ++s) { const float vv = V[s * P + e] * WST[s];
#pragma unroll
          for (int i = 0; i < 32; i += 4) { const f32x4 k4 = *(const LAS f32x4*)(Kk + s * P + dg + i); acc[i] += k4.x * vv; acc[i + 1] += k4.y * vv; acc[i + 2] += k4.z * vv; acc[i + 3] += k4.w * vv; } }
      float* oc = a.out + O_SC + sidx * HD * HD;
#pragma unroll
      for (int i = 0; i < 32; ++i) oc[(size_t)(dg + i) * HD + e] = acc[i];
      if (tid < 128) { float v = decay * N0[tid]; for (int s = 0; s < 32; ++s) v += WST[s] * Kk[s * P + tid]; a.out[O_SN + sidx * HD + tid] = v; }
      if (tid == 0) a.out[O_SM + sidx] = SC[2]; }
}

__device__ __forceinline__ void phase_e(const Args& a, const Ctx& c_in0, int l) {
    const Ctx c = relaunder(c_in0);
    const bf16* PROJ = (const bf16*)(a.ws + WS_BIG); bf16* MIX = (bf16*)(a.ws + WS_H);
    constexpr int NATT = NB * NH * 32;
#if (PE_EN & 1)
    for (int u = c.vcu; u < NATT; u += c.G) {
        const int gq = u & 31, bhh = u >> 5, b = bhh >> 3, h = bhh & 7;
        const int c0 = 4 * gq, jstart = c0 >= 8 ? 0 : 8 - c0, NT = 12 - jstart, ci = c.wave >> 1;
        const int krow0 = b * SEQ + (c0 - 8 + jstart) * 64;
        const int alo = ci - jstart, ahi = ci + 8 - jstart;
        const int R0 = (ci + 8 - jstart) * 64 + (c.wave & 1) * 32;
        attn_unit(c, PROJ + (size_t)(b * SEQ + c0 * 64) * NPROJ + C_Q + h * HD, NPROJ, c.wave * 32, PROJ + (size_t)krow0 * NPROJ + C_K + h * HD, PROJ + (size_t)krow0 * NPROJ + C_V + h * HD, NPROJ,
                  NT, alo < 0 ? 0 : alo, ahi, NT * 64, R0, a.rel_bias + (size_t)(l * NH + h) * 257, MIX + (size_t)(b * SEQ + c0 * 64) * D + 512 + h * HD, D, true);
    }
#endif
#if (PE_EN & 4)
    for (int u = c.vcu; u < 16 * NGRP; u += c.G) m3_unit(a, c, l, u);
#endif
}
__device__ __forceinline__ void phase_d_sample(const Args& a, const Ctx& c_in0, int l) {
    const Ctx c = relaunder(c_in0);
    const bf16* PROJ = (const bf16*)(a.ws + WS_BIG); bf16* MIX = (bf16*)(a.ws + WS_H);
#if (PE_EN & 2)
    for (int su = c.vcu; su < SBATCH * NH; su += c.G) {
        const int b = su >> 3, h = su & 7;
        const bf16* SK = (const bf16*)(a.ws + WS_SK + (size_t)(l & 1) * SKV_IMG) + (size_t)b * SKV_ROWS * 1024 + h * HD; const bf16* SV = (const bf16*)(a.ws + WS_SV + (size_t)(l & 1) * SKV_IMG) + (size_t)b * SKV_ROWS * 1024 + h * HD;
        attn_unit(c, PROJ + (size_t)(MP + b * SSEQ) * NPROJ + C_Q + h * HD, NPROJ, 0, SK, SV, 1024, 10, 0, 8, 544, 512, a.rel_bias + (size_t)(l * NH + h) * 257,
                  MIX + (size_t)(MP + b * SSEQ) * D + 512 + h * HD, D, c.wave == 0);
    }
#endif
#if (PE_EN & 8)
    for (int u = c.vcu - SBATCH * NH; u >= 0 && u < SBATCH * MH; u += c.G) ms_unit(a, c, l, u);
#endif
    if (l + 1 < DEPTH) { constexpr int W0 = SBATCH * NH + SBATCH * MH;
        if (c.G > W0) { if (c.vcu >= W0) build_kv_image(a, c.vcu - W0, c.G - W0, c.tid, l + 1); }
        else build_kv_image(a, c.vcu, c.G, c.tid, l + 1); }
    __syncthreads();
}
typedef const __attribute__((address_space(4))) Args* KArgP;
#if defined(__HIP_DEVICE_COMPILE__)
__device__ __forceinline__ Args get_args() { KArgP p = (KArgP)__builtin_amdgcn_kernarg_segment_ptr(); asm volatile("" : "+s"(p)); return *p; }
#else
__device__ Args get_args();
#endif
__global__ void __launch_bounds__(NTHREADS, 2) fwd(Args args) {
    extern __shared__ __attribute__((aligned(16))) unsigned char lds_raw[];
    Ctx c; c.lds = (LAS unsigned char*)lds_raw; c.wave = __builtin_amdgcn_readfirstlane((int)threadIdx.x >> 6); c.tid = hw_tid(c.wave); c.lane = c.tid & 63;
    c.G = gridDim.x; { const int bx = blockIdx.x; c.vcu = (c.G % 8 == 0) ? (bx % 8) * (c.G / 8) + bx / 8 : bx; }
    volatile LAS unsigned* MISC = (volatile LAS unsigned*)(c.lds + MISC_OFF);
    { const int t0 = hw_tid(c.wave); if (t0 < 16) MISC[t0] = 0u; }
    __syncthreads();
    unsigned* barw = (unsigned*)(get_args().ws + WS_CTL) + 4096;
    XcdBarrier bar; bar.bar = barw; bar.x = 0; bar.st = nullptr;
    const int lo = args.ph_lo, hi = args.ph_hi;
    const bool multi = (hi - lo) > 1;
    if (multi) bar = xcd_barrier_post(barw, MISC + 8, hw_tid(c.wave) == 0);
#define IN(k) (lo <= (k) && (k) < hi)
#define SEAM(k) do { if (IN(k) && IN((k) + 1)) xcd_barrier(bar.bar, bar.x, bar.st, c.wave); } while (0)
    for (int l = 0; l < DEPTH; ++l) {
        const int pb = l * NPH_LAYER;
        if (IN(pb + 0)) {
#if (PH_EN >> 1) & 1
            { const Args A_ = get_args(); phase_norm<true>(A_, c, l); }
#if (PH_DUP >> 1) & 1
            { __syncthreads(); const Args A_ = get_args(); phase_norm<true>(A_, c, l); }
#endif
#endif
 __syncthreads(); SEAM(pb + 0); }
        if (IN(pb + 1)) {
            const Args A_ = get_args(); bf16* H = (bf16*)(A_.ws + WS_H); bf16* BIG = (bf16*)(A_.ws + WS_BIG);
            bf16* XBp = (bf16*)(A_.ws + WS_XB); const float* RS = (const float*)(A_.ws + WS_RSTD);
            pg8::Gemm g{XBp, (const bf16*)(A_.ws + WS_WIN), MP, NPROJ, D}; pg8::StaticOrder S; S.init(MP, NPROJ, c.G, (int)blockIdx.x, WGM_B);
            pg8::EpiProj E{BIG, NPROJ, A_.q_norm_g + l * HD, A_.k_norm_g + l * HD, (LAS float*)(c.lds + SCR_OFF), RS};

#if (PH_EN >> 2) & 1
            for (int rep_ = 0, nrep_ = ((PH_DUP >> 2) & 1) ? A_.rep : 1; rep_ < nrep_; ++rep_) pg8::gemm_phase<pg8::EpiProj, pg8::StaticOrder, true, true>(c.lds, g, S, E, c.wave);
            { SEpiBf16 SE{BIG + (size_t)MP * NPROJ, NPROJ, 0, RS + MP}; sample_gemm(c.lds, c.wave, c.vcu, c.G, XBp + (size_t)MP * D, g.Bt, NPROJ, D, SE); }
#endif

            SEAM(pb + 1);
        }
        if (IN(pb + 2)) {
#if (PH_EN >> 3) & 1
            { const Args A_ = get_args(); phase_c<true>(A_, c, l); }
#if (PH_DUP >> 3) & 1
            { __syncthreads(); const Args A_ = get_args(); phase_c<false>(A_, c, l); }
#endif
#endif
 SEAM(pb + 2); }
        if (IN(pb + 3)) {
#if (PH_EN >> 4) & 1
            { const Args A_ = get_args(); phase_d(A_, c, l); }
            { const Args A_ = get_args(); phase_d_sample(A_, c, l); }
#if (PH_DUP >> 4) & 1
            { __syncthreads(); const Args A_ = get_args(); phase_d(A_, c, l); }
#endif
#endif
 SEAM(pb + 3); }
        if (IN(pb + 4)) {
#if (PH_EN >> 5) & 1
            { const Args A_ = get_args(); phase_e(A_, c, l); }
#if (PH_DUP >> 5) & 1
            { __syncthreads(); const Args A_ = get_args(); phase_e(A_, c, l); }
#endif
#endif
 __syncthreads(); SEAM(pb + 4); }
        if (IN(pb + 5)) {
            const Args A_ = get_args(); bf16* H = (bf16*)(A_.ws + WS_H);
            pg8::Gemm g{H, (const bf16*)(A_.ws + WS_WOUT), MP, D, D}; pg8::StaticOrder S; S.init(MP, D, c.G, (int)blockIdx.x, WGM_F);
            pg8::EpiResAdd E{(bf16*)(A_.ws + WS_XB), A_.out, D, false, (float*)(A_.ws + WS_PART), (LAS float*)(c.lds + SCR_OFF)};

#if (PH_EN >> 6) & 1
            pg8::gemm_phase<pg8::EpiResAdd, pg8::StaticOrder, true, true>(c.lds, g, S, E, c.wave);
            { SEpiResAdd SE{(bf16*)(A_.ws + WS_XB) + (size_t)MP * D, A_.out + (size_t)MP * D, D, false, (float*)(A_.ws + WS_PARTS)}; sample_gemm(c.lds, c.wave, c.vcu, c.G, H + (size_t)MP * D, g.Bt, D, D, SE); }
#if (PH_DUP >> 6) & 1
            { pg8::EpiBf16<0> E2{(bf16*)(A_.ws + WS_BIG), D, nullptr, (LAS float*)(c.lds + SCR_OFF), 0}; pg8::gemm_phase<pg8::EpiBf16<0>, pg8::StaticOrder, true, true>(c.lds, g, S, E2, c.wave); }
#endif
#endif

            SEAM(pb + 5);
        }
        if (IN(pb + 6)) {
            const Args A_ = get_args(); bf16* H = (bf16*)(A_.ws + WS_H); bf16* BIG = (bf16*)(A_.ws + WS_BIG);
            bf16* XBp = (bf16*)(A_.ws + WS_XB); const float* RS = (const float*)(A_.ws + WS_PART);
            pg8::Gemm g{XBp, (const bf16*)(A_.ws + WS_WUP), MP, FF, D}; pg8::StaticOrder S; S.init(MP, FF, c.G, (int)blockIdx.x, WGM_H);
            pg8::EpiBf16<1> E{BIG, FF, RS, (LAS float*)(c.lds + SCR_OFF), 8};

#if (PH_EN >> 8) & 1
            for (int rep_ = 0, nrep_ = ((PH_DUP >> 8) & 1) ? A_.rep : 1; rep_ < nrep_; ++rep_) pg8::gemm_phase<pg8::EpiBf16<1>, pg8::StaticOrder, true, true>(c.lds, g, S, E, c.wave);
            { LAS float* tb = (LAS float*)(c.lds + SCR_OFF) + 3072;
              { const int t_ = hw_tid(c.wave); if (t_ < MS) { const float* ps = (const float*)(A_.ws + WS_PARTS); float s = 0.f; for (int q = 0; q < 32; ++q) s += ps[q * MS + t_]; tb[t_] = fast_rsqrt(s * (1.0f / D) + EPS); } }
              __syncthreads();
              SEpiBf16 SE{BIG + (size_t)MP * FF, FF, 1, (const float*)tb}; sample_gemm(c.lds, c.wave, c.vcu, c.G, XBp + (size_t)MP * D, g.Bt, FF, D, SE); }
#endif

            SEAM(pb + 6);
        }
        if (IN(pb + 7)) {
            const Args A_ = get_args(); bf16* BIG = (bf16*)(A_.ws + WS_BIG);
            pg8::Gemm g{BIG, (const bf16*)(A_.ws + WS_WDN), MP, D, FF}; pg8::StaticOrder S; S.init(MP, D, c.G, (int)blockIdx.x, WGM_I);
            pg8::EpiResAdd E{(bf16*)(A_.ws + WS_XB), A_.out, D, l == DEPTH - 1, nullptr, (LAS float*)(c.lds + SCR_OFF)};

#if (PH_EN >> 9) & 1
            pg8::gemm_phase<pg8::EpiResAdd, pg8::StaticOrder, true, true>(c.lds, g, S, E, c.wave);
            { SEpiResAdd SE{(bf16*)(A_.ws + WS_XB) + (size_t)MP * D, A_.out + (size_t)MP * D, D, l == DEPTH - 1, nullptr}; sample_gemm(c.lds, c.wave, c.vcu, c.G, BIG + (size_t)MP * FF, g.Bt, D, FF, SE); }
#if (PH_DUP >> 9) & 1
            { pg8::EpiBf16<0> E2{(bf16*)(A_.ws + WS_H), D, nullptr, (LAS float*)(c.lds + SCR_OFF), 0}; pg8::gemm_phase<pg8::EpiBf16<0>, pg8::StaticOrder, true, true>(c.lds, g, S, E2, c.wave); }
#endif
#endif

            SEAM(pb + 7);
        }
    }
#undef IN
#undef SEAM
}

extern "C" void kernel_launch(void* const* d_in, const int* in_sizes, int n_in, void* d_out, int out_size, void* d_ws, size_t ws_size, hipStream_t stream) {
    static int grid = 0;
    if (grid == 0) {
        if (n_in != 21 || (size_t)out_size != O_END || ws_size < WS_END) { fprintf(stderr, "kernel_launch: shape mismatch n_in %d out %d ws %zu (need %zu)\n", n_in, out_size, ws_size, (size_t)WS_END); grid = -1; return; }
        int dev = 0, cus = 0, per_cu = 0;
        if (hipGetDevice(&dev) != hipSuccess || hipDeviceGetAttribute(&cus, hipDeviceAttributeMultiprocessorCount, dev) != hipSuccess) { grid = -1; return; }
        if (hipFuncSetAttribute((const void*)fwd, hipFuncAttributeMaxDynamicSharedMemorySize, LDS_BYTES) != hipSuccess) { fprintf(stderr, "kernel_launch: hipFuncSetAttribute failed\n"); grid = -1; return; }
        if (hipOccupancyMaxActiveBlocksPerMultiprocessor(&per_cu, (const void*)fwd, NTHREADS, LDS_BYTES) != hipSuccess || per_cu < 1) { fprintf(stderr, "kernel_launch: occupancy query says %d\n", per_cu); }
        (void)hipGetLastError();
        grid = cus;
    }
    if (grid < 0) return;
    (void)hipMemsetAsync((char*)d_ws + WS_CTL, 0, CTL_BYTES, stream);
    Args a{};
    a.x_prompt = (const float*)d_in[0]; a.x_sample = (const float*)d_in[1]; a.cache_k = (const float*)d_in[2]; a.cache_v = (const float*)d_in[3]; a.state_conv = (const float*)d_in[4];
    a.state_c = (const float*)d_in[5]; a.state_n = (const float*)d_in[6]; a.state_m = (const float*)d_in[7]; a.norm_mix_g = (const float*)d_in[8]; a.w_in = (const float*)d_in[9];
    a.conv_w = (const float*)d_in[10]; a.q_norm_g = (const float*)d_in[11]; a.k_norm_g = (const float*)d_in[12]; a.rel_bias = (const float*)d_in[13]; a.b_igate = (const float*)d_in[14];
    a.b_fgate = (const float*)d_in[15]; a.mlstm_norm_g = (const float*)d_in[16]; a.w_out = (const float*)d_in[17]; a.norm_mlp_g = (const float*)d_in[18]; a.w_up = (const float*)d_in[19];
    a.w_down = (const float*)d_in[20]; a.out = (float*)d_out; a.ws = (unsigned char*)d_ws;
#if MK_PER_PHASE
    for (int p = 0; p < NPHASES; ++p) { a.ph_lo = p; a.ph_hi = p + 1; a.rep = 2; hipLaunchKernelGGL(fwd, dim3(grid), dim3(NTHREADS), LDS_BYTES, stream, a); }
#else
    a.ph_lo = 0; a.ph_hi = NPHASES; a.rep = 2; hipLaunchKernelGGL(fwd, dim3(grid), dim3(NTHREADS), LDS_BYTES, stream, a);
#endif
    const hipError_t le = hipPeekAtLastError();
    if (le != hipSuccess) fprintf(stderr, "kernel_launch: launch failed: %s\n", hipGetErrorName(le));
}
```

Before: 13.23 ms.

## Move sample mixers into conv phase and restore separate MLP norm phase

Sample-group attention and mLSTM units now run inside the conv/prep phase on a dedicated subset of workgroups, with sample K/V normalisation and Q-norm done per unit inside the attention routine. The fused RMSNorm partial-sum accumulation in the residual epilogues is removed, and a standalone norm phase is reinserted before the up-projection. This aims to overlap the small sample work with prompt work and to simplify the epilogues. The cost is an extra grid-wide phase per layer and a separate pass over activations for the norm.

```diff
diff --git a/kernel.hip b/kernel.hip
--- a/kernel.hip
+++ b/kernel.hip
@@ -77,9 +77,7 @@
 constexpr size_t WS_SK = WS_GATE + (size_t)MR * 8 * 4;
 constexpr size_t WS_SV = WS_SK + 2 * SKV_IMG;
 constexpr size_t WS_RSTD = WS_SV + 2 * SKV_IMG;
-constexpr size_t WS_PART = WS_RSTD + (size_t)MR * 4;
-constexpr size_t WS_PARTS = WS_PART + (size_t)8 * MP * 4;
-constexpr size_t WS_END = WS_PARTS + (size_t)32 * MS * 4;
+constexpr size_t WS_END = WS_RSTD + (size_t)MR * 4;
 static_assert(WS_END <= 1235000000ull, "workspace budget");
 
 constexpr int RING_BYTES = 131072;
@@ -109,7 +107,6 @@
 
 namespace pg8 {
 typedef unsigned short bf16_t;
-constexpr int MP_ROWS = 32768;
 constexpr int BM = 256, BK = 64, HALF = 128, HTB = HALF * BK * 2, STAGE_BYTES = 8 * HTB, NXCD = 8, WGM = 4;
 __host__ __device__ __forceinline__ int lds_byte(int r, int c) { const int st = (r >> 4) * 2 + (c >> 5), rr = r & 15, cc = c & 31, ob = rr * 64 + cc * 2; return st * 1024 + (ob ^ (((ob >> 9) & 1) << 5)); }
 __host__ __device__ __forceinline__ void stage_rc(int b, int& R, int& C) { const int st = b / 1024, sb = b % 1024, swz = sb ^ (((sb >> 9) & 1) << 5); R = (st >> 1) * 16 + swz / 64; C = (st & 1) * 32 + (swz % 64) / 2; }
@@ -131,15 +128,8 @@
 template <int ACT  > struct EpiBf16 {
     static constexpr bool PERM = true, AFTER_DRAIN = false;
     static constexpr bool RSL = true;
-    bf16_t* O; int ldc; const float* rstd; LAS float* T; int npart;
-    __device__ __forceinline__ void rs_fetch(const Unit& u, int tid, int par) const { if (rstd && tid < BM) {
-        float v;
-        if (npart) { float s = 0.f;
-#pragma unroll
-            for (int p = 0; p < 8; ++p) s += rstd[(size_t)p * MP_ROWS + u.pm * BM + tid];
-            v = fast_rsqrt(s * (1.0f / 2048.0f) + 1e-6f); }
-        else v = rstd[u.pm * BM + tid];
-        (T + 2048 + par * BM)[tid] = v; } }
+    bf16_t* O; int ldc; const float* rstd; LAS float* T;
+    __device__ __forceinline__ void rs_fetch(const Unit& u, int tid, int par) const { if (rstd && tid < BM) (T + 2048 + par * BM)[tid] = rstd[u.pm * BM + tid]; }
     __device__ __forceinline__ void operator()(const f32x4 (&acc)[2][2][4][2], const Unit& u, int wr, int wc, int fr, int fq, int par) const {
         const int row0 = u.pm * BM + wr * 64 + fr; const int col0 = u.pn * BM + wc * 32 + 8 * fq;
 #pragma unroll
@@ -215,14 +205,9 @@
 struct EpiResAdd {
     static constexpr bool RSL = false;
     static constexpr bool PERM = true, AFTER_DRAIN = false;
-    bf16_t* XB; float* Y; int ldc; bool fin; float* part; LAS float* T;
+    bf16_t* XB; float* Y; int ldc; bool fin;
     __device__ __forceinline__ void operator()(const f32x4 (&acc)[2][2][4][2], const Unit& u, int wr, int wc, int fr, int fq, int) const {
         const int row0 = u.pm * BM + wr * 64 + fr, col0 = u.pn * BM + wc * 32 + 8 * fq;
-        float ss[2][4];
-#pragma unroll
-        for (int ai = 0; ai < 2; ++ai)
-#pragma unroll
-            for (int m = 0; m < 4; ++m) ss[ai][m] = 0.f;
         u32x4 r[2][4][2];
 #pragma unroll
         for (int ai = 0; ai < 2; ++ai)
@@ -238,20 +223,8 @@
                 for (int bj = 0; bj < 2; ++bj) { const u32x4 w = r[ai][m][bj]; const f32x4 a0 = acc[ai][bj][m][0], a1 = acc[ai][bj][m][1];
                     const f32x4 v0 = (f32x4){bflo(w.x) + a0[0], bfhi(w.x) + a0[1], bflo(w.y) + a0[2], bfhi(w.y) + a0[3]}, v1 = (f32x4){bflo(w.z) + a1[0], bfhi(w.z) + a1[1], bflo(w.w) + a1[2], bfhi(w.w) + a1[3]};
                     const size_t off = (size_t)(row0 + ai * HALF + m * 16) * ldc + col0 + bj * HALF;
-                    ss[ai][m] += (v0[0] * v0[0] + v0[1] * v0[1]) + (v0[2] * v0[2] + v0[3] * v0[3]) + (v1[0] * v1[0] + v1[1] * v1[1]) + (v1[2] * v1[2] + v1[3] * v1[3]);
                     if (fin) { *(f32x4*)(Y + off) = v0; *(f32x4*)(Y + off + 4) = v1; }
                     else { u32x4 o; o.x = cvtpk(v0[0], v0[1]); o.y = cvtpk(v0[2], v0[3]); o.z = cvtpk(v1[0], v1[1]); o.w = cvtpk(v1[2], v1[3]); *(u32x4*)(XB + off) = o; } }
-        if (part) {
-            const int lane = fr + 16 * fq;
-#pragma unroll
-            for (int ai = 0; ai < 2; ++ai)
-#pragma unroll
-                for (int m = 0; m < 4; ++m) { float s = ss[ai][m]; s += shx(s, 16, lane); s += shx(s, 32, lane);
-                    if (fq == 0) T[(ai * HALF + wr * 64 + m * 16 + fr) * 4 + wc] = s; }
-            asm volatile("s_waitcnt lgkmcnt(0)" ::: "memory"); __builtin_amdgcn_s_barrier(); asm volatile("" ::: "memory");
-            const int tid = (wr * 4 + wc) * 64 + lane;
-            if (tid < BM) { const f32x4 t = *(const LAS f32x4*)(T + tid * 4); part[(size_t)u.pn * MP_ROWS + u.pm * BM + tid] = (t[0] + t[1]) + (t[2] + t[3]); }
-        }
     }
 };
 
@@ -379,20 +352,17 @@
 }
 
 struct SEpiBf16 { bf16* O; int ldc; int act; const float* rstd;
-    __device__ __forceinline__ void operator()(int row, int col, f32x4 s0, f32x4 s1, int) const {
+    __device__ __forceinline__ void operator()(int row, int col, f32x4 s0, f32x4 s1) const {
         { const float r_ = rstd[row]; s0 = s0 * r_; s1 = s1 * r_; }
         if (act) {
 #pragma unroll
             for (int j = 0; j < 4; ++j) { const float a = fmaxf(s0[j], 0.f), b = fmaxf(s1[j], 0.f); s0[j] = a * a; s1[j] = b * b; } }
         u32x4 w; w.x = cvtpk(s0[0], s0[1]); w.y = cvtpk(s0[2], s0[3]); w.z = cvtpk(s1[0], s1[1]); w.w = cvtpk(s1[2], s1[3]);
         *(u32x4*)(O + (size_t)row * ldc + col) = w; } };
-struct SEpiResAdd { bf16* XB; float* Y; int ldc; bool fin; float* parts;
-    __device__ __forceinline__ void operator()(int row, int col, f32x4 s0, f32x4 s1, int lane) const {
+struct SEpiResAdd { bf16* XB; float* Y; int ldc; bool fin;
+    __device__ __forceinline__ void operator()(int row, int col, f32x4 s0, f32x4 s1) const {
         const size_t off = (size_t)row * ldc + col; const u32x4 w = *(const u32x4*)(XB + off);
         const f32x4 v0 = (f32x4){bflo(w.x) + s0[0], bfhi(w.x) + s0[1], bflo(w.y) + s0[2], bfhi(w.y) + s0[3]}, v1 = (f32x4){bflo(w.z) + s1[0], bfhi(w.z) + s1[1], bflo(w.w) + s1[2], bfhi(w.w) + s1[3]};
-        if (parts) { float s = (v0[0] * v0[0] + v0[1] * v0[1]) + (v0[2] * v0[2] + v0[3] * v0[3]) + (v1[0] * v1[0] + v1[1] * v1[1]) + (v1[2] * v1[2] + v1[3] * v1[3]);
-            s += shx(s, 1, lane); s += shx(s, 2, lane); s += shx(s, 4, lane);
-            if ((lane & 7) == 0) parts[(size_t)(col >> 6) * 256 + row] = s; }
         if (fin) { *(f32x4*)(Y + off) = v0; *(f32x4*)(Y + off + 4) = v1; }
         else { u32x4 o; o.x = cvtpk(v0[0], v0[1]); o.y = cvtpk(v0[2], v0[3]); o.z = cvtpk(v1[0], v1[1]); o.w = cvtpk(v1[2], v1[3]); *(u32x4*)(XB + off) = o; } } };
 template <class Epi>
@@ -437,7 +407,7 @@
         f32x4 s0 = *(const LAS f32x4*)(red + row * 64 + col), s1 = *(const LAS f32x4*)(red + row * 64 + col + 4);
 #pragma unroll
         for (int w = 1; w < 8; ++w) { s0 = s0 + *(const LAS f32x4*)(red + w * 4096 + row * 64 + col); s1 = s1 + *(const LAS f32x4*)(red + w * 4096 + row * 64 + col + 4); }
-        E(rt * 64 + row, ct * 64 + col, s0, s1, lane);
+        E(rt * 64 + row, ct * 64 + col, s0, s1);
     }
     __syncthreads();
 }
@@ -555,7 +525,7 @@
 struct Ctx {
     LAS unsigned char* lds; int tid, lane, wave, G, vcu;
 };
-constexpr int NPH_LAYER = 8, NPHASES = DEPTH * NPH_LAYER;
+constexpr int NPH_LAYER = 9, NPHASES = DEPTH * NPH_LAYER;
 __device__ __forceinline__ int hw_tid(int wave) { int ln; asm volatile("v_mbcnt_lo_u32_b32 %0, -1, 0\n\tv_mbcnt_hi_u32_b32 %0, -1, %0" : "=v"(ln)); return wave * 64 + ln; }
 __device__ __forceinline__ Ctx relaunder(const Ctx& c) { Ctx d = c; const int t = hw_tid(c.wave); d.tid = t; d.lane = t & 63; return d; }
 
@@ -754,10 +724,14 @@
     if (c.tid == 0) { float* ms = (float*)(a.ws + WS_MSC) + (size_t)unit * 4; ms[0] = blast + amax; ms[1] = blast; }
 }
 
+__device__ __forceinline__ void sample_mixers(const Args& a, const Ctx& c, int l);
 template <bool WITH_QK>
 __device__ __forceinline__ void phase_c(const Args& a, const Ctx& c_in0, int l) {
     const Ctx c = relaunder(c_in0);
     bf16* PROJ = (bf16*)(a.ws + WS_BIG); bf16* MIX = (bf16*)(a.ws + WS_H);
+    constexpr int WSMP = SBATCH * NH + SBATCH * MH;
+    const bool split = c.G > 2 * WSMP;
+    if (WITH_QK && (!split || c.vcu < WSMP)) sample_mixers(a, c, l);
     for (int u = c.vcu; u < 16 * NGRP; u += c.G) m1_unit(a, c, l, u);
     const int gw = c.vcu * NWAVES + c.wave, NGW = c.G * NWAVES;
     if (WITH_QK) {
@@ -767,41 +741,19 @@
 #pragma unroll
         for (int j = 0; j < 4; ++j) { gqv[j] = *(const f32x4*)(gq + gi + 4 * j); gkv[j] = *(const f32x4*)(gk + gi + 4 * j); }
         bf16* SK = (bf16*)(a.ws + WS_SK + (size_t)(l & 1) * SKV_IMG); bf16* SV = (bf16*)(a.ws + WS_SV + (size_t)(l & 1) * SKV_IMG);
-        constexpr int NIT = 2 * MS + NB * KEEP;
+        constexpr int NIT = NB * KEEP;
         for (int it = gw; it < NIT; it += NGW) {
-            const bool samp = it < 2 * MS;
-            const int row = samp ? MP + (it >> 1) : ((it - 2 * MS) / KEEP) * SEQ + (SEQ - KEEP) + ((it - 2 * MS) % KEEP);
-            const int isk = samp ? (it & 1) : 1;
-            bf16* p = PROJ + (size_t)row * NPROJ + (isk ? C_K : C_Q) + 16 * c.lane;
+            const int row = (it / KEEP) * SEQ + (SEQ - KEEP) + (it % KEEP);
+            const bf16* p = PROJ + (size_t)row * NPROJ + C_K + 16 * c.lane;
             const u32x4 w0 = *(const u32x4*)p, w1 = *(const u32x4*)(p + 8);
-            float x[16] = {bflo(w0.x), bfhi(w0.x), bflo(w0.y), bfhi(w0.y), bflo(w0.z), bfhi(w0.z), bflo(w0.w), bfhi(w0.w),
-                           bflo(w1.x), bfhi(w1.x), bflo(w1.y), bfhi(w1.y), bflo(w1.z), bfhi(w1.z), bflo(w1.w), bfhi(w1.w)};
-            u32x4 o0 = w0, o1 = w1;
-            if (samp) {
-                float ss = 0.f;
-#pragma unroll
-                for (int i = 0; i < 16; ++i) ss += x[i] * x[i];
-                ss += shx(ss, 1, c.lane); ss += shx(ss, 2, c.lane); ss += shx(ss, 4, c.lane);
-                const float rstd = fast_rsqrt(ss * (1.f / HD) + EPS);
-#pragma unroll
-                for (int j = 0; j < 4; ++j) { const f32x4 gg = isk ? gkv[j] : gqv[j]; x[4 * j] *= rstd * gg.x; x[4 * j + 1] *= rstd * gg.y; x[4 * j + 2] *= rstd * gg.z; x[4 * j + 3] *= rstd * gg.w; }
-                o0.x = cvtpk(x[0], x[1]); o0.y = cvtpk(x[2], x[3]); o0.z = cvtpk(x[4], x[5]); o0.w = cvtpk(x[6], x[7]);
-                o1.x = cvtpk(x[8], x[9]); o1.y = cvtpk(x[10], x[11]); o1.z = cvtpk(x[12], x[13]); o1.w = cvtpk(x[14], x[15]);
-                *(u32x4*)p = o0; *(u32x4*)(p + 8) = o1;
-            }
-            if (isk) {
-                float* ok; float* ov; size_t imgoff = 0;
-                if (!samp) { const int b = row / SEQ, t = row % SEQ; const size_t o = ((size_t)(l * NB + b) * KEEP + (t - (SEQ - KEEP))) * 1024 + 16 * c.lane; ok = a.out + O_PK + o; ov = a.out + O_PV + o; }
-                else { const int sr = row - MP, b = sr / SSEQ, t = sr % SSEQ; const size_t o = ((size_t)(l * SBATCH + b) * SSEQ + t) * 1024 + 16 * c.lane; ok = a.out + O_SK + o; ov = a.out + O_SV + o;
-                    imgoff = ((size_t)b * SKV_ROWS + 512 + t) * 1024 + 16 * c.lane; }
-                const bf16* pv = PROJ + (size_t)row * NPROJ + C_V + 16 * c.lane;
-                const u32x4 v0 = *(const u32x4*)pv, v1 = *(const u32x4*)(pv + 8);
-#pragma unroll
-                for (int j = 0; j < 4; ++j) *(f32x4*)(ok + 4 * j) = (f32x4){x[4 * j], x[4 * j + 1], x[4 * j + 2], x[4 * j + 3]};
-                *(f32x4*)(ov + 0) = (f32x4){bflo(v0.x), bfhi(v0.x), bflo(v0.y), bfhi(v0.y)}; *(f32x4*)(ov + 4) = (f32x4){bflo(v0.z), bfhi(v0.z), bflo(v0.w), bfhi(v0.w)};
-                *(f32x4*)(ov + 8) = (f32x4){bflo(v1.x), bfhi(v1.x), bflo(v1.y), bfhi(v1.y)}; *(f32x4*)(ov + 12) = (f32x4){bflo(v1.z), bfhi(v1.z), bflo(v1.w), bfhi(v1.w)};
-                if (samp) { *(u32x4*)(SK + imgoff) = o0; *(u32x4*)(SK + imgoff + 8) = o1; *(u32x4*)(SV + imgoff) = v0; *(u32x4*)(SV + imgoff + 8) = v1; }
-            }
+            const bf16* pv = PROJ + (size_t)row * NPROJ + C_V + 16 * c.lane;
+            const u32x4 v0 = *(const u32x4*)pv, v1 = *(const u32x4*)(pv + 8);
+            const int b = row / SEQ, t = row % SEQ; const size_t o = ((size_t)(l * NB + b) * KEEP + (t - (SEQ - KEEP))) * 1024 + 16 * c.lane;
+            float* ok = a.out + O_PK + o; float* ov = a.out + O_PV + o;
+            *(f32x4*)(ok + 0) = (f32x4){bflo(w0.x), bfhi(w0.x), bflo(w0.y), bfhi(w0.y)}; *(f32x4*)(ok + 4) = (f32x4){bflo(w0.z), bfhi(w0.z), bflo(w0.w), bfhi(w0.w)};
+            *(f32x4*)(ok + 8) = (f32x4){bflo(w1.x), bfhi(w1.x), bflo(w1.y), bfhi(w1.y)}; *(f32x4*)(ok + 12) = (f32x4){bflo(w1.z), bfhi(w1.z), bflo(w1.w), bfhi(w1.w)};
+            *(f32x4*)(ov + 0) = (f32x4){bflo(v0.x), bfhi(v0.x), bflo(v0.y), bfhi(v0.y)}; *(f32x4*)(ov + 4) = (f32x4){bflo(v0.z), bfhi(v0.z), bflo(v0.w), bfhi(v0.w)};
+            *(f32x4*)(ov + 8) = (f32x4){bflo(v1.x), bfhi(v1.x), bflo(v1.y), bfhi(v1.y)}; *(f32x4*)(ov + 12) = (f32x4){bflo(v1.z), bfhi(v1.z), bflo(v1.w), bfhi(v1.w)};
         }
     }
     {
@@ -810,7 +762,8 @@
 #pragma unroll
         for (int i = 0; i < 8; ++i) { w0[i] = a.conv_w[(size_t)(l * 3 + 0) * 512 + ch + i]; w1[i] = a.conv_w[(size_t)(l * 3 + 1) * 512 + ch + i]; w2[i] = a.conv_w[(size_t)(l * 3 + 2) * 512 + ch + i]; }
         constexpr int NSEG = SEQ / 32, NITEM = NB * NSEG + SBATCH;
-        for (int it = gw; it < NITEM; it += NGW) {
+        const int gwc = split ? (c.vcu - WSMP) * NWAVES + c.wave : gw, NGWc = split ? (c.G - WSMP) * NWAVES : NGW;
+        for (int it = gwc; it >= 0 && it < NITEM; it += NGWc) {
             float u2[8], u1[8]; int rowb; bool samp = it >= NB * NSEG; int b, seg = 0;
             if (!samp) { b = it / NSEG; seg = it % NSEG; rowb = b * SEQ + seg * 32; } else { b = it - NB * NSEG; rowb = MP + b * SSEQ; }
 #pragma unroll
@@ -947,7 +900,7 @@
         PK4(p0, 0, pa0); PK4(p0, 8, pa1); PK4(p1, 0, pa2); PK4(p1, 8, pa3);                                                                    \
     }
 __device__ __forceinline__ void attn_unit(const Ctx& c, const bf16* __restrict__ Qb, int LDQ, int qrow, const bf16* __restrict__ Kh, const bf16* __restrict__ Vh, int LDK, int NT, int alo, int ahi, int kend,
-                                          int R0  , const float* __restrict__ bias_g, bf16* __restrict__ Ob, int LDO, bool do_store) {
+                                          int R0  , const float* __restrict__ bias_g, bf16* __restrict__ Ob, int LDO, bool do_store, const float* __restrict__ qgain = nullptr) {
     int tid = c.tid; asm volatile("" : "+v"(tid));
     const int wid = c.wave, lane = tid & 63, r32 = lane & 31, hi = lane >> 5;
     const int ldsb = (int)(uintptr_t)c.lds;
@@ -962,6 +915,21 @@
     { const bf16* Qw = Qb + (size_t)(qrow + r32) * LDQ + hi * 8;
 #pragma unroll
       for (int d0 = 0; d0 < 8; ++d0) qr[d0] = *(const bf16x8*)(Qw + d0 * 16); }
+    if (qgain) {
+        float f[8][8]; float ss = 0.f;
+#pragma unroll
+        for (int d0 = 0; d0 < 8; ++d0) { const u32x4 w = *reinterpret_cast<const u32x4*>(&qr[d0]);
+            f[d0][0] = bflo(w.x); f[d0][1] = bfhi(w.x); f[d0][2] = bflo(w.y); f[d0][3] = bfhi(w.y); f[d0][4] = bflo(w.z); f[d0][5] = bfhi(w.z); f[d0][6] = bflo(w.w); f[d0][7] = bfhi(w.w);
+#pragma unroll
+            for (int i = 0; i < 8; ++i) ss += f[d0][i] * f[d0][i]; }
+        ss = half_swap_add(ss);
+        const float rq = fast_rsqrt(ss * (1.f / HD) + EPS);
+#pragma unroll
+        for (int d0 = 0; d0 < 8; ++d0) { const f32x4 g0 = *(const f32x4*)(qgain + d0 * 16 + hi * 8), g1 = *(const f32x4*)(qgain + d0 * 16 + hi * 8 + 4);
+            u32x4 s; s.x = cvtpk(f[d0][0] * rq * g0[0], f[d0][1] * rq * g0[1]); s.y = cvtpk(f[d0][2] * rq * g0[2], f[d0][3] * rq * g0[3]);
+            s.z = cvtpk(f[d0][4] * rq * g1[0], f[d0][5] * rq * g1[1]); s.w = cvtpk(f[d0][6] * rq * g1[2], f[d0][7] * rq * g1[3]);
+            qr[d0] = *reinterpret_cast<bf16x8*>(&s); }
+    }
     asm volatile("" ::: "memory");
     const unsigned dbase = (unsigned)ldsb + (unsigned)wid * 1024u;
 #define ATT_FILL(kt_, vt_, sk_, sv_) do { const unsigned dk_ = dbase + (unsigned)(sk_) * 16384u, dv_ = dbase + VRING + (unsigned)(sv_) * 16384u; \
@@ -1238,23 +1206,44 @@
     for (int u = c.vcu; u < 16 * NGRP; u += c.G) m3_unit(a, c, l, u);
 #endif
 }
-__device__ __forceinline__ void phase_d_sample(const Args& a, const Ctx& c_in0, int l) {
-    const Ctx c = relaunder(c_in0);
+__device__ __forceinline__ void sample_kv_prep(const Args& a, const Ctx& c, int l, int b, int h) {
+    int tid = c.tid; asm volatile("" : "+v"(tid));
+    const int lane = tid & 63, row = tid >> 4, c8 = (tid & 15) * 8;
+    const bf16* PROJ = (const bf16*)(a.ws + WS_BIG);
+    bf16* SK = (bf16*)(a.ws + WS_SK + (size_t)(l & 1) * SKV_IMG); bf16* SV = (bf16*)(a.ws + WS_SV + (size_t)(l & 1) * SKV_IMG);
+    const size_t ro = (size_t)(MP + b * SSEQ + row) * NPROJ + h * HD + c8;
+    const u32x4 kq = *(const u32x4*)(PROJ + ro + C_K), vq = *(const u32x4*)(PROJ + ro + C_V);
+    float x[8] = {bflo(kq.x), bfhi(kq.x), bflo(kq.y), bfhi(kq.y), bflo(kq.z), bfhi(kq.z), bflo(kq.w), bfhi(kq.w)};
+    float ss = 0.f;
+#pragma unroll
+    for (int i = 0; i < 8; ++i) ss += x[i] * x[i];
+    ss += shx(ss, 1, lane); ss += shx(ss, 2, lane); ss += shx(ss, 4, lane); ss += shx(ss, 8, lane);
+    const float rk = fast_rsqrt(ss * (1.f / HD) + EPS);
+    const float* gk = a.k_norm_g + l * HD + c8; const f32x4 g0 = *(const f32x4*)gk, g1 = *(const f32x4*)(gk + 4);
+    x[0] *= rk * g0[0]; x[1] *= rk * g0[1]; x[2] *= rk * g0[2]; x[3] *= rk * g0[3]; x[4] *= rk * g1[0]; x[5] *= rk * g1[1]; x[6] *= rk * g1[2]; x[7] *= rk * g1[3];
+    u32x4 o; o.x = cvtpk(x[0], x[1]); o.y = cvtpk(x[2], x[3]); o.z = cvtpk(x[4], x[5]); o.w = cvtpk(x[6], x[7]);
+    const size_t io = ((size_t)b * SKV_ROWS + 512 + row) * 1024 + h * HD + c8;
+    *(u32x4*)(SK + io) = o; *(u32x4*)(SV + io) = vq;
+    const size_t oo = ((size_t)(l * SBATCH + b) * SSEQ + row) * 1024 + h * HD + c8;
+    float* ok = a.out + O_SK + oo; float* ov = a.out + O_SV + oo;
+    *(f32x4*)ok = (f32x4){x[0], x[1], x[2], x[3]}; *(f32x4*)(ok + 4) = (f32x4){x[4], x[5], x[6], x[7]};
+    *(f32x4*)ov = (f32x4){bflo(vq.x), bfhi(vq.x), bflo(vq.y), bfhi(vq.y)}; *(f32x4*)(ov + 4) = (f32x4){bflo(vq.z), bfhi(vq.z), bflo(vq.w), bfhi(vq.w)};
+    asm volatile("s_waitcnt vmcnt(0)" ::: "memory"); __syncthreads();
+}
+__device__ __forceinline__ void sample_mixers(const Args& a, const Ctx& c, int l) {
     const bf16* PROJ = (const bf16*)(a.ws + WS_BIG); bf16* MIX = (bf16*)(a.ws + WS_H);
 #if (PE_EN & 2)
     for (int su = c.vcu; su < SBATCH * NH; su += c.G) {
         const int b = su >> 3, h = su & 7;
+        sample_kv_prep(a, c, l, b, h);
         const bf16* SK = (const bf16*)(a.ws + WS_SK + (size_t)(l & 1) * SKV_IMG) + (size_t)b * SKV_ROWS * 1024 + h * HD; const bf16* SV = (const bf16*)(a.ws + WS_SV + (size_t)(l & 1) * SKV_IMG) + (size_t)b * SKV_ROWS * 1024 + h * HD;
-        attn_unit(c, PROJ + (size_t)(MP + b * SSEQ) * NPROJ + C_Q + h * HD, NPROJ, 0, SK, SV, 1024, 10, 0, 8, 544, 512, a.rel_bias + (size_t)(l * NH + h) * 257,
-                  MIX + (size_t)(MP + b * SSEQ) * D + 512 + h * HD, D, c.wave == 0);
+        attn_unit(c, PROJ + (size_t)(MP + b * SSEQ) * NPROJ + C_Q + h * HD, NPROJ, 0, SK, SV, 1024, 9, 0, 8, 544, 512, a.rel_bias + (size_t)(l * NH + h) * 257,
+                  MIX + (size_t)(MP + b * SSEQ) * D + 512 + h * HD, D, c.wave == 0, a.q_norm_g + l * HD);
     }
 #endif
 #if (PE_EN & 8)
     for (int u = c.vcu - SBATCH * NH; u >= 0 && u < SBATCH * MH; u += c.G) ms_unit(a, c, l, u);
 #endif
-    if (l + 1 < DEPTH) { constexpr int W0 = SBATCH * NH + SBATCH * MH;
-        if (c.G > W0) { if (c.vcu >= W0) build_kv_image(a, c.vcu - W0, c.G - W0, c.tid, l + 1); }
-        else build_kv_image(a, c.vcu, c.G, c.tid, l + 1); }
     __syncthreads();
 }
 typedef const __attribute__((address_space(4))) Args* KArgP;
@@ -1311,7 +1300,7 @@
         if (IN(pb + 3)) {
 #if (PH_EN >> 4) & 1
             { const Args A_ = get_args(); phase_d(A_, c, l); }
-            { const Args A_ = get_args(); phase_d_sample(A_, c, l); }
+            { const Args A_ = get_args(); if (l + 1 < DEPTH) build_kv_image(A_, c.vcu, c.G, hw_tid(c.wave), l + 1); }
 #if (PH_DUP >> 4) & 1
             { __syncthreads(); const Args A_ = get_args(); phase_d(A_, c, l); }
 #endif
@@ -1328,48 +1317,53 @@
         if (IN(pb + 5)) {
             const Args A_ = get_args(); bf16* H = (bf16*)(A_.ws + WS_H);
             pg8::Gemm g{H, (const bf16*)(A_.ws + WS_WOUT), MP, D, D}; pg8::StaticOrder S; S.init(MP, D, c.G, (int)blockIdx.x, WGM_F);
-            pg8::EpiResAdd E{(bf16*)(A_.ws + WS_XB), A_.out, D, false, (float*)(A_.ws + WS_PART), (LAS float*)(c.lds + SCR_OFF)};
+            pg8::EpiResAdd E{(bf16*)(A_.ws + WS_XB), A_.out, D, false};
 
 #if (PH_EN >> 6) & 1
             pg8::gemm_phase<pg8::EpiResAdd, pg8::StaticOrder, true, true>(c.lds, g, S, E, c.wave);
-            { SEpiResAdd SE{(bf16*)(A_.ws + WS_XB) + (size_t)MP * D, A_.out + (size_t)MP * D, D, false, (float*)(A_.ws + WS_PARTS)}; sample_gemm(c.lds, c.wave, c.vcu, c.G, H + (size_t)MP * D, g.Bt, D, D, SE); }
+            { SEpiResAdd SE{(bf16*)(A_.ws + WS_XB) + (size_t)MP * D, A_.out + (size_t)MP * D, D, false}; sample_gemm(c.lds, c.wave, c.vcu, c.G, H + (size_t)MP * D, g.Bt, D, D, SE); }
 #if (PH_DUP >> 6) & 1
-            { pg8::EpiBf16<0> E2{(bf16*)(A_.ws + WS_BIG), D, nullptr, (LAS float*)(c.lds + SCR_OFF), 0}; pg8::gemm_phase<pg8::EpiBf16<0>, pg8::StaticOrder, true, true>(c.lds, g, S, E2, c.wave); }
+            { pg8::EpiBf16<0> E2{(bf16*)(A_.ws + WS_BIG), D, nullptr, (LAS float*)(c.lds + SCR_OFF)}; pg8::gemm_phase<pg8::EpiBf16<0>, pg8::StaticOrder, true, true>(c.lds, g, S, E2, c.wave); }
 #endif
 #endif
 
             SEAM(pb + 5);
         }
         if (IN(pb + 6)) {
+#if (PH_EN >> 7) & 1
+            { const Args A_ = get_args(); phase_norm<false>(A_, c, l); }
+#if (PH_DUP >> 7) & 1
+            { __syncthreads(); const Args A_ = get_args(); phase_norm<false>(A_, c, l); }
+#endif
+#endif
+ SEAM(pb + 6); }
+        if (IN(pb + 7)) {
             const Args A_ = get_args(); bf16* H = (bf16*)(A_.ws + WS_H); bf16* BIG = (bf16*)(A_.ws + WS_BIG);
-            bf16* XBp = (bf16*)(A_.ws + WS_XB); const float* RS = (const float*)(A_.ws + WS_PART);
+            bf16* XBp = (bf16*)(A_.ws + WS_XB); const float* RS = (const float*)(A_.ws + WS_RSTD);
             pg8::Gemm g{XBp, (const bf16*)(A_.ws + WS_WUP), MP, FF, D}; pg8::StaticOrder S; S.init(MP, FF, c.G, (int)blockIdx.x, WGM_H);
-            pg8::EpiBf16<1> E{BIG, FF, RS, (LAS float*)(c.lds + SCR_OFF), 8};
+            pg8::EpiBf16<1> E{BIG, FF, RS, (LAS float*)(c.lds + SCR_OFF)};
 
 #if (PH_EN >> 8) & 1
             for (int rep_ = 0, nrep_ = ((PH_DUP >> 8) & 1) ? A_.rep : 1; rep_ < nrep_; ++rep_) pg8::gemm_phase<pg8::EpiBf16<1>, pg8::StaticOrder, true, true>(c.lds, g, S, E, c.wave);
-            { LAS float* tb = (LAS float*)(c.lds + SCR_OFF) + 3072;
-              { const int t_ = hw_tid(c.wave); if (t_ < MS) { const float* ps = (const float*)(A_.ws + WS_PARTS); float s = 0.f; for (int q = 0; q < 32; ++q) s += ps[q * MS + t_]; tb[t_] = fast_rsqrt(s * (1.0f / D) + EPS); } }
-              __syncthreads();
-              SEpiBf16 SE{BIG + (size_t)MP * FF, FF, 1, (const float*)tb}; sample_gemm(c.lds, c.wave, c.vcu, c.G, XBp + (size_t)MP * D, g.Bt, FF, D, SE); }
-#endif
-
-            SEAM(pb + 6);
-        }
-        if (IN(pb + 7)) {
+            { SEpiBf16 SE{BIG + (size_t)MP * FF, FF, 1, RS + MP}; sample_gemm(c.lds, c.wave, c.vcu, c.G, XBp + (size_t)MP * D, g.Bt, FF, D, SE); }
+#endif
+
+            SEAM(pb + 7);
+        }
+        if (IN(pb + 8)) {
             const Args A_ = get_args(); bf16* BIG = (bf16*)(A_.ws + WS_BIG);
             pg8::Gemm g{BIG, (const bf16*)(A_.ws + WS_WDN), MP, D, FF}; pg8::StaticOrder S; S.init(MP, D, c.G, (int)blockIdx.x, WGM_I);
-            pg8::EpiResAdd E{(bf16*)(A_.ws + WS_XB), A_.out, D, l == DEPTH - 1, nullptr, (LAS float*)(c.lds + SCR_OFF)};
+            pg8::EpiResAdd E{(bf16*)(A_.ws + WS_XB), A_.out, D, l == DEPTH - 1};
 
 #if (PH_EN >> 9) & 1
             pg8::gemm_phase<pg8::EpiResAdd, pg8::StaticOrder, true, true>(c.lds, g, S, E, c.wave);
-            { SEpiResAdd SE{(bf16*)(A_.ws + WS_XB) + (size_t)MP * D, A_.out + (size_t)MP * D, D, l == DEPTH - 1, nullptr}; sample_gemm(c.lds, c.wave, c.vcu, c.G, BIG + (size_t)MP * FF, g.Bt, D, FF, SE); }
+            { SEpiResAdd SE{(bf16*)(A_.ws + WS_XB) + (size_t)MP * D, A_.out + (size_t)MP * D, D, l == DEPTH - 1}; sample_gemm(c.lds, c.wave, c.vcu, c.G, BIG + (size_t)MP * FF, g.Bt, D, FF, SE); }
 #if (PH_DUP >> 9) & 1
-            { pg8::EpiBf16<0> E2{(bf16*)(A_.ws + WS_H), D, nullptr, (LAS float*)(c.lds + SCR_OFF), 0}; pg8::gemm_phase<pg8::EpiBf16<0>, pg8::StaticOrder, true, true>(c.lds, g, S, E2, c.wave); }
-#endif
-#endif
-
-            SEAM(pb + 7);
+            { pg8::EpiBf16<0> E2{(bf16*)(A_.ws + WS_H), D, nullptr, (LAS float*)(c.lds + SCR_OFF)}; pg8::gemm_phase<pg8::EpiBf16<0>, pg8::StaticOrder, true, true>(c.lds, g, S, E2, c.wave); }
+#endif
+#endif
+
+            SEAM(pb + 8);
         }
     }
 #undef IN
```

Result: no change. 13.20 ms (-0.2%).
